# Optimization experiments

Hardware: AMD Instinct MI355X
Metric: run time of the kernel (lower is better)

Reference implementation:

```python
"""Two-layer hybrid post-norm decoder trunk (causal).

Layer 0 (even): one combined input projection whose columns are split between
  an mLSTM matrix-memory head group (4 heads, chunkwise-parallel, stabilised) and a
  multi-head latent attention head group (4 heads, low-rank q / kv, decoupled rotary key).
  Head-group outputs are concatenated and mapped by one output projection.
Layer 1 (odd): multi-scale causal average-pooling mixer (windows 2/4/8/16 over four
  channel groups, pool minus token), per-group linear map, per-channel scale.
Every layer: gated MLP with causal depthwise conv (width 3) between up-projection and activation.
Residuals: x <- LayerNorm(alpha * x + sublayer(x)), alpha = (2*DEPTH)**0.25 (DeepNorm).

Inputs: x (BATCH, SEQ, D_MODEL) float32, positions (BATCH, SEQ) int32, plus weights.
Output: (BATCH, SEQ, D_MODEL).
"""
import jax, jax.numpy as jnp
from jax import lax
import numpy as np

D_MODEL = 1024
BATCH = 8
SEQ = 4096
DEPTH = 2

MLSTM_HEADS = 4
MLSTM_HEAD_DIM = D_MODEL // 8
MLSTM_WIDTH = MLSTM_HEADS * MLSTM_HEAD_DIM
MLSTM_CHUNK = 64
MLA_HEADS = 4
MLA_NOPE_DIM = D_MODEL // 8
MLA_ROPE_DIM = 64
MLA_V_DIM = D_MODEL // 8
MLA_Q_LORA = D_MODEL // 4
MLA_KV_LORA = D_MODEL // 8
MLA_WIDTH = MLA_HEADS * MLA_V_DIM
ROPE_THETA = 10000.0
ATTN_BLOCK = 128
POOL_WINDOWS = (2, 4, 8, 16)
POOL_GROUPS = len(POOL_WINDOWS)
POOL_GROUP_DIM = D_MODEL // POOL_GROUPS
FFN_DIM = ((8 * D_MODEL // 3 + 127) // 128) * 128
CONV_WIDTH = 3
LN_EPS = 1e-5
RMS_EPS = 1e-6
DEEPNORM_ALPHA = (2 * DEPTH) ** 0.25
DEEPNORM_BETA = (8 * DEPTH) ** -0.25
N_EVEN = (DEPTH + 1) // 2
N_ODD = DEPTH // 2
IN_SIZES = (MLSTM_WIDTH, MLSTM_WIDTH, MLSTM_WIDTH, MLSTM_WIDTH, MLSTM_HEADS, MLSTM_HEADS,
            MLA_Q_LORA, MLA_KV_LORA, MLA_ROPE_DIM)
IN_COLS = sum(IN_SIZES)


def layer_norm(x, g, b):
    xf = x.astype(jnp.float32)
    mu = jnp.mean(xf, axis=-1, keepdims=True)
    var = jnp.mean(jnp.square(xf - mu), axis=-1, keepdims=True)
    return ((xf - mu) * lax.rsqrt(var + LN_EPS) * g + b).astype(x.dtype)


def rms_norm(x, g):
    xf = x.astype(jnp.float32)
    return (xf * lax.rsqrt(jnp.mean(jnp.square(xf), axis=-1, keepdims=True) + RMS_EPS) * g).astype(x.dtype)


def rope_tables(positions):
    inv_freq = ROPE_THETA ** (-jnp.arange(0, MLA_ROPE_DIM, 2, dtype=jnp.float32) / MLA_ROPE_DIM)
    ang = positions.astype(jnp.float32)[..., None] * inv_freq
    return jnp.cos(ang), jnp.sin(ang)


def apply_rope(x, cos, sin):
    xf = x.astype(jnp.float32)
    x1, x2 = jnp.split(xf, 2, axis=-1)
    return jnp.concatenate([x1 * cos - x2 * sin, x2 * cos + x1 * sin], axis=-1).astype(x.dtype)


def mlstm_chunkwise(q, k, v, i_pre, f_pre):
    """Stabilised mLSTM, chunkwise-parallel. q,k,v (B,H,S,d); i_pre,f_pre (B,H,S).
    C_t = f_t C_{t-1} + i_t v_t k_t^T, n_t = f_t n_{t-1} + i_t k_t,
    h_t = C_t q_t / max(|n_t . q_t|, 1), i_t = exp(i_pre), f_t = sigmoid(f_pre);
    states are carried scaled by exp(-m_t) with running-max m_t."""
    B, H, S, d = q.shape
    L = MLSTM_CHUNK
    nc = S // L
    f32 = jnp.float32

    def chunks(t):
        return jnp.moveaxis(t.astype(f32).reshape(B, H, nc, L, *t.shape[3:]), 2, 0)

    qc, kc, vc = chunks(q), chunks(k), chunks(v)
    ic = chunks(i_pre)
    bc = jnp.cumsum(chunks(jax.nn.log_sigmoid(f_pre.astype(f32))), axis=-1)
    causal = jnp.tril(jnp.ones((L, L), dtype=bool))

    def step(carry, xs):
        C, n, m = carry
        q_, k_, v_, i_, b_ = xs
        D = jnp.where(causal, b_[..., :, None] - b_[..., None, :] + i_[..., None, :], -jnp.inf)
        inter = b_ + m[..., None]
        m_t = jnp.maximum(jnp.max(D, axis=-1), inter)
        A = jnp.einsum('bhtk,bhsk->bhts', q_, k_) * jnp.exp(D - m_t[..., None])
        sc = jnp.exp(inter - m_t)
        num = jnp.einsum('bhts,bhsv->bhtv', A, v_) + sc[..., None] * jnp.einsum('bhvk,bhtk->bhtv', C, q_)
        den = jnp.sum(A, axis=-1) + sc * jnp.einsum('bhk,bhtk->bht', n, q_)
        h = num / jnp.maximum(jnp.abs(den), jnp.exp(-m_t))[..., None]
        b_last = b_[..., -1]
        g = b_last[..., None] - b_ + i_
        m_new = jnp.maximum(b_last + m, jnp.max(g, axis=-1))
        w = jnp.exp(g - m_new[..., None])
        decay = jnp.exp(b_last + m - m_new)
        C = decay[..., None, None] * C + jnp.einsum('bhs,bhsv,bhsk->bhvk', w, v_, k_)
        n = decay[..., None] * n + jnp.einsum('bhs,bhsk->bhk', w, k_)
        return (C, n, m_new), h

    init = (jnp.zeros((B, H, d, d), f32), jnp.zeros((B, H, d), f32), jnp.zeros((B, H), f32))
    _, h = lax.scan(step, init, (qc, kc, vc, ic, bc))
    return jnp.moveaxis(h, 0, 2).reshape(B, H, S, d).astype(q.dtype)


def causal_attention_blocked(q, k, v):
    """Causal softmax attention swept over 128-query blocks. q,k (B,H,S,dk), v (B,H,S,dv)."""
    B, H, S, dk = q.shape
    nb = S // ATTN_BLOCK
    scale = dk ** -0.5
    qb = jnp.moveaxis(q.reshape(B, H, nb, ATTN_BLOCK, dk), 2, 0)
    key_pos = jnp.arange(S)

    def one_block(args):
        idx, qblk = args
        s = jnp.einsum('bhqd,bhkd->bhqk', qblk, k, preferred_element_type=jnp.float32) * scale
        q_pos = idx * ATTN_BLOCK + jnp.arange(ATTN_BLOCK)
        mask = key_pos[None, :] <= q_pos[:, None]
        p = jax.nn.softmax(jnp.where(mask, s, -jnp.inf), axis=-1)
        return jnp.einsum('bhqk,bhkd->bhqd', p.astype(v.dtype), v)

    o = lax.map(one_block, (jnp.arange(nb), qb))
    return jnp.moveaxis(o, 0, 2).reshape(B, H, S, v.shape[-1])


def hybrid_mixer(x, cos, sin, w_in, b_igate, b_fgate, mlstm_norm, q_norm, kv_norm, w_uq, w_ukv, w_out):
    B, S, _ = x.shape
    h = x @ w_in
    offs = np.cumsum(IN_SIZES)[:-1].tolist()
    q_m, k_m, v_m, o_m, i_pre, f_pre, c_q, c_kv, k_r = jnp.split(h, offs, axis=-1)

    def heads(t, nh):
        return t.reshape(B, S, nh, -1).transpose(0, 2, 1, 3)

    hm = mlstm_chunkwise(heads(q_m, MLSTM_HEADS),
                         heads(k_m, MLSTM_HEADS) * (MLSTM_HEAD_DIM ** -0.5),
                         heads(v_m, MLSTM_HEADS),
                         (i_pre + b_igate).transpose(0, 2, 1),
                         (f_pre + b_fgate).transpose(0, 2, 1))
    hm = rms_norm(hm.transpose(0, 2, 1, 3), mlstm_norm.reshape(MLSTM_HEADS, MLSTM_HEAD_DIM))
    y_m = (hm * jax.nn.sigmoid(o_m.reshape(B, S, MLSTM_HEADS, MLSTM_HEAD_DIM))).reshape(B, S, MLSTM_WIDTH)

    q = (rms_norm(c_q, q_norm) @ w_uq).reshape(B, S, MLA_HEADS, MLA_NOPE_DIM + MLA_ROPE_DIM)
    q_nope, q_rope = q[..., :MLA_NOPE_DIM], q[..., MLA_NOPE_DIM:]
    q_rope = apply_rope(q_rope, cos[:, :, None, :], sin[:, :, None, :])
    kv = (rms_norm(c_kv, kv_norm) @ w_ukv).reshape(B, S, MLA_HEADS, MLA_NOPE_DIM + MLA_V_DIM)
    k_nope, v = kv[..., :MLA_NOPE_DIM], kv[..., MLA_NOPE_DIM:]
    k_rope = jnp.broadcast_to(apply_rope(k_r, cos, sin)[:, :, None, :], (B, S, MLA_HEADS, MLA_ROPE_DIM))
    qh = jnp.concatenate([q_nope, q_rope], axis=-1).transpose(0, 2, 1, 3)
    kh = jnp.concatenate([k_nope, k_rope], axis=-1).transpose(0, 2, 1, 3)
    y_a = causal_attention_blocked(qh, kh, v.transpose(0, 2, 1, 3))
    y_a = y_a.transpose(0, 2, 1, 3).reshape(B, S, MLA_WIDTH)

    return jnp.concatenate([y_m, y_a], axis=-1) @ w_out


def pool_mixer(x, pool_w, layer_scale):
    B, S, D = x.shape
    xf = x.astype(jnp.float32)
    cs = jnp.concatenate([jnp.zeros((B, 1, D), jnp.float32), jnp.cumsum(xf, axis=1)], axis=1)
    t = jnp.arange(S)
    outs = []
    for g, w in enumerate(POOL_WINDOWS):
        sl = slice(g * POOL_GROUP_DIM, (g + 1) * POOL_GROUP_DIM)
        start = jnp.maximum(t + 1 - w, 0)
        csg = cs[..., sl]
        mean = (csg[:, 1:] - csg[:, start]) / (t + 1 - start).astype(jnp.float32)[:, None]
        outs.append(mean - xf[..., sl])
    pooled = jnp.stack(outs, axis=2).astype(x.dtype)
    y = jnp.einsum('bsgc,gcd->bsgd', pooled, pool_w).reshape(B, S, D)
    return y * layer_scale


def conv_ffn(x, w_up, conv_w, conv_b, w_down):
    S = x.shape[1]
    u = x @ w_up
    up = jnp.pad(u, ((0, 0), (CONV_WIDTH - 1, 0), (0, 0)))
    u = sum(up[:, j:j + S] * conv_w[j] for j in range(CONV_WIDTH)) + conv_b
    gate, val = jnp.split(u, 2, axis=-1)
    return (jax.nn.silu(gate) * val) @ w_down


def setup_inputs(seed: int = 0) -> dict:
    key = jax.random.key(seed)
    ks = jax.random.split(key, 24)
    f32 = jnp.float32

    def nrm(k, shape, scale):
        return jax.random.normal(k, shape, f32) * scale

    x = jax.random.normal(ks[0], (BATCH, SEQ, D_MODEL), f32)
    positions = (jnp.arange(SEQ, dtype=jnp.int32)[None, :]
                 + jax.random.randint(ks[1], (BATCH, 1), 0, 1024, dtype=jnp.int32))
    v_lo = 2 * MLSTM_WIDTH
    even_w_in = nrm(ks[2], (N_EVEN, D_MODEL, IN_COLS), D_MODEL ** -0.5)
    even_w_in = even_w_in.at[..., v_lo:v_lo + MLSTM_WIDTH].multiply(DEEPNORM_BETA)
    even_b_igate = -2.0 + nrm(ks[3], (N_EVEN, MLSTM_HEADS), 0.1)
    even_b_fgate = jnp.linspace(3.0, 6.0, MLSTM_HEADS, dtype=f32)[None] + nrm(ks[4], (N_EVEN, MLSTM_HEADS), 0.1)
    even_mlstm_norm = 1.0 + nrm(ks[5], (N_EVEN, MLSTM_WIDTH), 0.05)
    even_q_norm = 1.0 + nrm(ks[6], (N_EVEN, MLA_Q_LORA), 0.05)
    even_kv_norm = 1.0 + nrm(ks[7], (N_EVEN, MLA_KV_LORA), 0.05)
    even_w_uq = nrm(ks[8], (N_EVEN, MLA_Q_LORA, MLA_HEADS * (MLA_NOPE_DIM + MLA_ROPE_DIM)), MLA_Q_LORA ** -0.5)
    w_ukv = nrm(ks[9], (N_EVEN, MLA_KV_LORA, MLA_HEADS, MLA_NOPE_DIM + MLA_V_DIM), MLA_KV_LORA ** -0.5)
    even_w_ukv = w_ukv.at[..., MLA_NOPE_DIM:].multiply(DEEPNORM_BETA).reshape(N_EVEN, MLA_KV_LORA, -1)
    even_w_out = nrm(ks[10], (N_EVEN, MLSTM_WIDTH + MLA_WIDTH, D_MODEL), DEEPNORM_BETA * (MLSTM_WIDTH + MLA_WIDTH) ** -0.5)
    odd_pool_w = nrm(ks[11], (N_ODD, POOL_GROUPS, POOL_GROUP_DIM, POOL_GROUP_DIM), DEEPNORM_BETA * POOL_GROUP_DIM ** -0.5)
    odd_layer_scale = 1.0 + nrm(ks[12], (N_ODD, D_MODEL), 0.1)
    ffn_w_up = nrm(ks[13], (DEPTH, D_MODEL, 2 * FFN_DIM), DEEPNORM_BETA * D_MODEL ** -0.5)
    ffn_conv_w = nrm(ks[14], (DEPTH, CONV_WIDTH, 2 * FFN_DIM), CONV_WIDTH ** -0.5)
    ffn_conv_b = nrm(ks[15], (DEPTH, 2 * FFN_DIM), 0.02)
    ffn_w_down = nrm(ks[16], (DEPTH, FFN_DIM, D_MODEL), DEEPNORM_BETA * FFN_DIM ** -0.5)
    ln_mix_g = 1.0 + nrm(ks[17], (DEPTH, D_MODEL), 0.05)
    ln_mix_b = nrm(ks[18], (DEPTH, D_MODEL), 0.02)
    ln_ffn_g = 1.0 + nrm(ks[19], (DEPTH, D_MODEL), 0.05)
    ln_ffn_b = nrm(ks[20], (DEPTH, D_MODEL), 0.02)
    return {"x": x, "positions": positions,
            "even_w_in": even_w_in, "even_b_igate": even_b_igate, "even_b_fgate": even_b_fgate,
            "even_mlstm_norm": even_mlstm_norm, "even_q_norm": even_q_norm, "even_kv_norm": even_kv_norm,
            "even_w_uq": even_w_uq, "even_w_ukv": even_w_ukv, "even_w_out": even_w_out,
            "odd_pool_w": odd_pool_w, "odd_layer_scale": odd_layer_scale,
            "ffn_w_up": ffn_w_up, "ffn_conv_w": ffn_conv_w, "ffn_conv_b": ffn_conv_b, "ffn_w_down": ffn_w_down,
            "ln_mix_g": ln_mix_g, "ln_mix_b": ln_mix_b, "ln_ffn_g": ln_ffn_g, "ln_ffn_b": ln_ffn_b}


def reference(x, positions, even_w_in, even_b_igate, even_b_fgate, even_mlstm_norm, even_q_norm,
              even_kv_norm, even_w_uq, even_w_ukv, even_w_out, odd_pool_w, odd_layer_scale,
              ffn_w_up, ffn_conv_w, ffn_conv_b, ffn_w_down, ln_mix_g, ln_mix_b, ln_ffn_g, ln_ffn_b):
    cos, sin = rope_tables(positions)
    for layer in range(DEPTH):
        e = layer // 2
        if layer % 2 == 0:
            y = hybrid_mixer(x, cos, sin, even_w_in[e], even_b_igate[e], even_b_fgate[e],
                             even_mlstm_norm[e], even_q_norm[e], even_kv_norm[e],
                             even_w_uq[e], even_w_ukv[e], even_w_out[e])
        else:
            y = pool_mixer(x, odd_pool_w[e], odd_layer_scale[e])
        x = layer_norm(DEEPNORM_ALPHA * x + y, ln_mix_g[layer], ln_mix_b[layer])
        y = conv_ffn(x, ffn_w_up[layer], ffn_conv_w[layer], ffn_conv_b[layer], ffn_w_down[layer])
        x = layer_norm(DEEPNORM_ALPHA * x + y, ln_ffn_g[layer], ln_ffn_b[layer])
    return x
```

## Files before the change

### kernel.hip

```cpp
#include <hip/hip_runtime.h>
#include <cstdio>
#include <cstdint>

typedef unsigned short bf16_t;
typedef short bf16x8 __attribute__((ext_vector_type(8)));
typedef float f32x4 __attribute__((ext_vector_type(4)));

constexpr int NB = 8, SEQ = 4096, DM = 1024, T = NB * SEQ;
constexpr int IN_COLS = 2504, NIN = 2560;
constexpr int FF = 2816, FF2 = 5632;
constexpr float ALPHA = 1.4142135623730951f;
constexpr float LN_EPS = 1e-5f, RMS_EPS = 1e-6f;

constexpr size_t MiB = 1u << 20;
constexpr size_t WS_WIN = 0, WS_WUQ = 5 * MiB, WS_WUKV = 6 * MiB, WS_WOUT = 7 * MiB, WS_WPOOL = 9 * MiB, WS_WUP = 10 * MiB, WS_WDN = 32 * MiB;
constexpr size_t WS_CTL = 44 * MiB, WS_COS = 46 * MiB, WS_SIN = 50 * MiB, WS_GI = 54 * MiB, WS_GF = 54 * MiB + 512 * 1024, WS_SSQ = 55 * MiB;
constexpr size_t WS_KR = 56 * MiB, WS_CKV = 60 * MiB, WS_CQ = 68 * MiB, WS_XNB = 84 * MiB, WS_H1 = 148 * MiB, WS_KVB = 276 * MiB, WS_QA = 340 * MiB, WS_Y = 388 * MiB;
constexpr size_t WS_HS = 388 * MiB;
constexpr size_t WS_YS_A = 148 * MiB;
constexpr size_t WS_G = 148 * MiB;
constexpr size_t WS_UH = 324 * MiB;
constexpr size_t WS_YS_B = 324 * MiB;
constexpr size_t WS_PB = 148 * MiB;
constexpr size_t WS_YS_C = 212 * MiB;
constexpr size_t WS_END = 512 * MiB;

__device__ __forceinline__ unsigned f2bf(float f) { unsigned u = __builtin_bit_cast(unsigned, f); return (u + 0x7fffu + ((u >> 16) & 1u)) >> 16; }
__device__ __forceinline__ float bf2f(bf16_t b) { return __builtin_bit_cast(float, ((unsigned)b) << 16); }
__device__ __forceinline__ float wave_sum(float v) {
#pragma unroll
    for (int o = 1; o < 64; o <<= 1) v += __shfl_xor(v, o);
    return v;
}
__device__ __forceinline__ float sigmoidf_(float x) { return 1.f / (1.f + __expf(-x)); }

__host__ __device__ __forceinline__ int rope_dim_of_slot(int p) { const int g = p >> 3, i = p & 7; return (i < 4) ? (4 * g + i) : (32 + 4 * g + (i - 4)); }

__global__ void k_prep_win(const float* __restrict__ w, bf16_t* __restrict__ dst) {
    const size_t idx = (size_t)blockIdx.x * blockDim.x + threadIdx.x; if (idx >= (size_t)NIN * DM) return;
    const int n = (int)(idx / DM), k = (int)(idx % DM);
    int oc = -1; float sc = 1.f;
    if (n < 2048) { oc = n; if (n >= 512 && n < 1024) sc = 0.08838834764831845f; }
    else if (n < 2304) oc = 2056 + (n - 2048);
    else if (n < 2432) oc = 2312 + (n - 2304);
    else if (n < 2496) oc = 2440 + rope_dim_of_slot(n - 2432);
    else if (n < 2500) oc = 2048 + (n - 2496);
    else if (n < 2504) oc = 2052 + (n - 2500);
    const float v = (oc >= 0) ? w[(size_t)k * IN_COLS + oc] * sc : 0.f;
    dst[idx] = (bf16_t)f2bf(v);
}
__global__ void k_prep_wuq(const float* __restrict__ w, const float* __restrict__ g, bf16_t* __restrict__ dst) {
    const int idx = blockIdx.x * blockDim.x + threadIdx.x; if (idx >= 768 * 256) return;
    const int n = idx / 256, k = idx % 256, h = n / 192, d = n % 192;
    const int oc = h * 192 + (d < 128 ? d : 128 + rope_dim_of_slot(d - 128));
    dst[idx] = (bf16_t)f2bf(w[(size_t)k * 768 + oc] * g[k]);
}
__global__ void k_prep_wukv(const float* __restrict__ w, const float* __restrict__ g, bf16_t* __restrict__ dst) {
    const int idx = blockIdx.x * blockDim.x + threadIdx.x; if (idx >= 1024 * 128) return;
    const int n = idx / 128, k = idx % 128;
    dst[idx] = (bf16_t)f2bf(w[(size_t)k * 1024 + n] * g[k]);
}
__global__ void k_prep_tr(const float* __restrict__ w, bf16_t* __restrict__ dst, int K, int N) {
    const size_t idx = (size_t)blockIdx.x * blockDim.x + threadIdx.x; if (idx >= (size_t)K * N) return;
    const int n = (int)(idx / K), k = (int)(idx % K);
    dst[idx] = (bf16_t)f2bf(w[(size_t)k * N + n]);
}
__global__ void k_prep_wup(const float* __restrict__ w, bf16_t* __restrict__ dst) {
    const size_t idx = (size_t)blockIdx.x * blockDim.x + threadIdx.x; if (idx >= (size_t)FF2 * DM) return;
    const int p = (int)(idx / DM), k = (int)(idx % DM);
    const int pn = p >> 8, r = p & 255, oc = ((r >> 7) ? FF : 0) + 128 * pn + (r & 127);
    dst[idx] = (bf16_t)f2bf(w[(size_t)k * FF2 + oc]);
}
__global__ void k_prep_x(const float* __restrict__ x, bf16_t* __restrict__ xb) {
    const size_t idx = (size_t)blockIdx.x * blockDim.x + threadIdx.x; if (idx >= (size_t)T * DM / 4) return;
    const f32x4 v = ((const f32x4*)x)[idx];
    uint2 o; o.x = f2bf(v[0]) | (f2bf(v[1]) << 16); o.y = f2bf(v[2]) | (f2bf(v[3]) << 16);
    ((uint2*)xb)[idx] = o;
}
__device__ __forceinline__ void sincos_reduced(double r, double& s, double& c) {
    const double r2 = r * r;
    double ss = 1.0, cc = 1.0;
#pragma unroll
    for (int n = 27; n >= 3; n -= 2) ss = 1.0 - ss * r2 / (double)((n) * (n - 1));
#pragma unroll
    for (int n = 26; n >= 2; n -= 2) cc = 1.0 - cc * r2 / (double)((n) * (n - 1));
    s = r * ss; c = cc;
}
__global__ void k_prep_rope(const int* __restrict__ pos, float* __restrict__ cs, float* __restrict__ sn) {
    const int idx = blockIdx.x * blockDim.x + threadIdx.x; if (idx >= T * 32) return;
    const int t = idx >> 5, r = idx & 31;
    const float inv_freq = (float)pow(10000.0, -(double)r / 32.0);
    const float ang = (float)pos[t] * inv_freq;
    const double a = (double)ang;
    const double n = rint(a * 0.15915494309189535);
    double rr = fma(-n, 6.283185307179586, a); rr = fma(-n, 2.4492935982947064e-16, rr);
    double s, c; sincos_reduced(rr, s, c);
    cs[idx] = (float)c; sn[idx] = (float)s;
}

template <class Epi>
__global__ __launch_bounds__(256) void k_sgemm(const bf16_t* __restrict__ A, const bf16_t* __restrict__ Bt, Epi epi, int lda, int ldb, int M, int N, int K, int pad_) {
    const int wid = threadIdx.x >> 6, lane = threadIdx.x & 63, fr = lane & 15, fq = lane >> 4;
    const int nbn = N / 128, bm = blockIdx.x / nbn, bn = blockIdx.x % nbn;
    const int r0 = bm * 128 + (wid >> 1) * 64, c0 = bn * 128 + (wid & 1) * 64;
    f32x4 acc[4][4];
#pragma unroll
    for (int i = 0; i < 4; ++i)
#pragma unroll
        for (int j = 0; j < 4; ++j) acc[i][j] = (f32x4){0.f, 0.f, 0.f, 0.f};
    const bf16_t* ap = A + (size_t)(r0 + fr) * lda + fq * 8;
    const bf16_t* bp = Bt + (size_t)(c0 + fr) * ldb + fq * 8;
    for (int k0 = 0; k0 < K; k0 += 32) {
        bf16x8 a[4], b[4];
#pragma unroll
        for (int i = 0; i < 4; ++i) { a[i] = *(const bf16x8*)(ap + (size_t)(16 * i) * lda + k0); b[i] = *(const bf16x8*)(bp + (size_t)(16 * i) * ldb + k0); }
#pragma unroll
        for (int mi = 0; mi < 4; ++mi)
#pragma unroll
            for (int ni = 0; ni < 4; ++ni) acc[mi][ni] = __builtin_amdgcn_mfma_f32_16x16x32_bf16(a[mi], b[ni], acc[mi][ni], 0, 0, 0);
    }
#pragma unroll
    for (int mi = 0; mi < 4; ++mi)
#pragma unroll
        for (int ni = 0; ni < 4; ++ni)
#pragma unroll
            for (int j = 0; j < 4; ++j) epi(r0 + 16 * mi + 4 * fq + j, c0 + 16 * ni + fr, acc[mi][ni][j]);
}
struct EpiWin { bf16_t* H1; float* Hs; __device__ void operator()(int r, int c, float v) const { if (c < 2048) H1[(size_t)r * 2048 + c] = (bf16_t)f2bf(v); else Hs[(size_t)r * 512 + (c - 2048)] = v; } };
struct EpiRs { bf16_t* O; const float* ssq; int ldo; int which; float inv_n; int pad; __device__ void operator()(int r, int c, float v) const {
    const float* s = ssq + (size_t)r * 8 + which * 4; const float rs = rsqrtf(((s[0] + s[1]) + (s[2] + s[3])) * inv_n + RMS_EPS); O[(size_t)r * ldo + c] = (bf16_t)f2bf(v * rs); } };
struct EpiF32 { float* O; const float* cscale; int ldo; int coff; __device__ void operator()(int r, int c, float v) const { O[(size_t)r * ldo + coff + c] = cscale ? v * cscale[coff + c] : v; } };
struct EpiB16 { bf16_t* O; int ldo; int pad; __device__ void operator()(int r, int c, float v) const { O[(size_t)r * ldo + c] = (bf16_t)f2bf(v); } };

__global__ __launch_bounds__(256) void k_rowpass(const float* __restrict__ Hs, const float* __restrict__ cs, const float* __restrict__ sn, const float* __restrict__ b_i, const float* __restrict__ b_f,
                                               bf16_t* __restrict__ CQ, bf16_t* __restrict__ CKV, bf16_t* __restrict__ KR, float* __restrict__ SSQ, float* __restrict__ GI, float* __restrict__ GF) {
    const int row = blockIdx.x * 4 + (threadIdx.x >> 6), lane = threadIdx.x & 63; if (row >= T) return;
    const float* h = Hs + (size_t)row * 512;
    const f32x4 q = *(const f32x4*)(h + lane * 4);
    float sq = (q[0] * q[0] + q[1] * q[1]) + (q[2] * q[2] + q[3] * q[3]); sq = wave_sum(sq);
    { uint2 o; o.x = f2bf(q[0]) | (f2bf(q[1]) << 16); o.y = f2bf(q[2]) | (f2bf(q[3]) << 16); *(uint2*)(CQ + (size_t)row * 256 + lane * 4) = o; }
    float sk = 0.f;
    if (lane < 32) { const f32x4 kv = *(const f32x4*)(h + 256 + lane * 4); sk = (kv[0] * kv[0] + kv[1] * kv[1]) + (kv[2] * kv[2] + kv[3] * kv[3]);
        uint2 o; o.x = f2bf(kv[0]) | (f2bf(kv[1]) << 16); o.y = f2bf(kv[2]) | (f2bf(kv[3]) << 16); *(uint2*)(CKV + (size_t)row * 128 + lane * 4) = o; }
    sk = wave_sum(sk);
    if (lane < 8) SSQ[(size_t)row * 8 + lane] = (lane == 0) ? sq : (lane == 4 ? sk : 0.f);
    if (lane < 32) { const int r = lane, g = r >> 2, i = r & 3; const float x1 = h[384 + 8 * g + i], x2 = h[384 + 8 * g + 4 + i], c = cs[(size_t)row * 32 + r], s = sn[(size_t)row * 32 + r];
        KR[(size_t)row * 64 + 8 * g + i] = (bf16_t)f2bf(x1 * c - x2 * s); KR[(size_t)row * 64 + 8 * g + 4 + i] = (bf16_t)f2bf(x2 * c + x1 * s); }
    if (lane < 4) { GI[(size_t)row * 4 + lane] = h[448 + lane] + b_i[lane]; GF[(size_t)row * 4 + lane] = h[452 + lane] + b_f[lane]; }
}
__global__ void k_rope_q(bf16_t* __restrict__ QA, const float* __restrict__ cs, const float* __restrict__ sn) {
    const int idx = blockIdx.x * blockDim.x + threadIdx.x; if (idx >= T * 4 * 32) return;
    const int row = idx >> 7, h = (idx >> 5) & 3, r = idx & 31, g = r >> 2, i = r & 3;
    bf16_t* p = QA + (size_t)row * 768 + h * 192 + 128 + 8 * g + i;
    const float x1 = bf2f(p[0]), x2 = bf2f(p[4]), c = cs[(size_t)row * 32 + r], s = sn[(size_t)row * 32 + r];
    p[0] = (bf16_t)f2bf(x1 * c - x2 * s); p[4] = (bf16_t)f2bf(x2 * c + x1 * s);
}

__global__ __launch_bounds__(256) void k_attn_naive(const bf16_t* __restrict__ QA, const bf16_t* __restrict__ KVB, const bf16_t* __restrict__ KR, bf16_t* __restrict__ Y) {
    __shared__ unsigned Kt[64][97];
    __shared__ unsigned Vt[64][65];
    const int qblk = blockIdx.x % (SEQ / 64), bh = blockIdx.x / (SEQ / 64), b = bh >> 2, h = bh & 3;
    const int tid = threadIdx.x, qi = tid >> 2, part = tid & 3;
    const int qpos = qblk * 64 + qi; const size_t qrow = (size_t)b * SEQ + qpos;
    float q[48];
#pragma unroll
    for (int i = 0; i < 48; ++i) q[i] = bf2f(QA[qrow * 768 + h * 192 + part * 48 + i]);
    float o[32];
#pragma unroll
    for (int i = 0; i < 32; ++i) o[i] = 0.f;
    float m = -1e30f, l = 0.f;
    const float scale = 0.07216878364870322f;
    for (int kt = 0; kt <= qblk; ++kt) {
        __syncthreads();
        for (int e = tid; e < 64 * 96; e += 256) { const int j = e / 96, c = e % 96; const size_t krow = (size_t)b * SEQ + kt * 64 + j;
            unsigned v; if (c < 64) v = *(const unsigned*)(KVB + krow * 1024 + h * 256 + 2 * c); else v = *(const unsigned*)(KR + krow * 64 + 2 * (c - 64)); Kt[j][c] = v; }
        for (int e = tid; e < 64 * 64; e += 256) { const int j = e / 64, c = e % 64; const size_t krow = (size_t)b * SEQ + kt * 64 + j; Vt[j][c] = *(const unsigned*)(KVB + krow * 1024 + h * 256 + 128 + 2 * c); }
        __syncthreads();
        for (int j = 0; j < 64; ++j) {
            float s = 0.f;
#pragma unroll
            for (int i = 0; i < 24; ++i) { const unsigned w = Kt[j][part * 24 + i]; s += q[2 * i] * __builtin_bit_cast(float, w << 16) + q[2 * i + 1] * __builtin_bit_cast(float, w & 0xffff0000u); }
            s += __shfl_xor(s, 1); s += __shfl_xor(s, 2);
            s *= scale;
            if (kt * 64 + j > qpos) s = -__builtin_inff();
            const float mn = fmaxf(m, s), al = __expf(m - mn), p = __expf(s - mn);
            l = l * al + p; m = mn;
#pragma unroll
            for (int i = 0; i < 16; ++i) { const unsigned w = Vt[j][part * 16 + i]; o[2 * i] = o[2 * i] * al + p * __builtin_bit_cast(float, w << 16); o[2 * i + 1] = o[2 * i + 1] * al + p * __builtin_bit_cast(float, w & 0xffff0000u); }
        }
    }
    const float il = 1.f / l;
#pragma unroll
    for (int i = 0; i < 32; ++i) Y[qrow * 1024 + 512 + h * 128 + part * 32 + i] = (bf16_t)f2bf(o[i] * il);
}

__global__ __launch_bounds__(256) void k_mlstm_naive(const bf16_t* __restrict__ H1, const float* __restrict__ GI, const float* __restrict__ GF, const float* __restrict__ nw, bf16_t* __restrict__ Y) {
    __shared__ float qs[128], ks[128], vs[128], red[8];
    const int b = blockIdx.x >> 2, h = blockIdx.x & 3, tid = threadIdx.x, v = tid >> 1, kh = tid & 1, wid = tid >> 6, lane = tid & 63;
    float C[64];
#pragma unroll
    for (int i = 0; i < 64; ++i) C[i] = 0.f;
    float n = 0.f;
    const float gw = nw[h * 128 + v];
    for (int s = 0; s < SEQ; ++s) {
        const size_t row = (size_t)b * SEQ + s;
        if (tid < 128) { qs[tid] = bf2f(H1[row * 2048 + h * 128 + tid]); ks[tid] = bf2f(H1[row * 2048 + 512 + h * 128 + tid]); vs[tid] = bf2f(H1[row * 2048 + 1024 + h * 128 + tid]); }
        const float ig = __expf(GI[row * 4 + h]), fg = sigmoidf_(GF[row * 4 + h]);
        __syncthreads();
        const float vv = vs[v] * ig; float acc = 0.f;
#pragma unroll
        for (int i = 0; i < 64; ++i) { C[i] = fg * C[i] + vv * ks[64 * kh + i]; acc += C[i] * qs[64 * kh + i]; }
        acc += __shfl_xor(acc, 1);
        float dp = 0.f;
        if (tid < 128) { n = fg * n + ig * ks[tid]; dp = n * qs[tid]; }
        dp = wave_sum(dp);
        if (lane == 0) red[wid] = dp;
        __syncthreads();
        const float den = red[0] + red[1];
        const float hv = acc / fmaxf(fabsf(den), 1.f);
        float sq = (kh == 0) ? hv * hv : 0.f; sq = wave_sum(sq);
        if (lane == 0) red[4 + wid] = sq;
        __syncthreads();
        const float rs = rsqrtf(((red[4] + red[5]) + (red[6] + red[7])) * (1.f / 128.f) + RMS_EPS);
        if (kh == 0) { const float og = sigmoidf_(bf2f(H1[row * 2048 + 1536 + h * 128 + v])); Y[row * 1024 + h * 128 + v] = (bf16_t)f2bf(hv * rs * gw * og); }
    }
}

__global__ __launch_bounds__(256) void k_ln(const float* xin, const float* __restrict__ ys, const float* __restrict__ g, const float* __restrict__ bta, float* out, bf16_t* __restrict__ outb) {
    const int row = blockIdx.x * 4 + (threadIdx.x >> 6), lane = threadIdx.x & 63; if (row >= T) return;
    f32x4 v[4]; float s = 0.f;
#pragma unroll
    for (int j = 0; j < 4; ++j) { const f32x4 a = *(const f32x4*)(xin + (size_t)row * DM + j * 256 + lane * 4), y = *(const f32x4*)(ys + (size_t)row * DM + j * 256 + lane * 4); v[j] = a * ALPHA + y; s += (v[j][0] + v[j][1]) + (v[j][2] + v[j][3]); }
    const float mean = wave_sum(s) * (1.f / DM); float s2 = 0.f;
#pragma unroll
    for (int j = 0; j < 4; ++j) { v[j] = v[j] - mean; s2 += (v[j][0] * v[j][0] + v[j][1] * v[j][1]) + (v[j][2] * v[j][2] + v[j][3] * v[j][3]); }
    const float rstd = rsqrtf(wave_sum(s2) * (1.f / DM) + LN_EPS);
#pragma unroll
    for (int j = 0; j < 4; ++j) { const int c = j * 256 + lane * 4; const f32x4 gg = *(const f32x4*)(g + c), bb = *(const f32x4*)(bta + c); const f32x4 o = v[j] * rstd * gg + bb;
        *(f32x4*)(out + (size_t)row * DM + c) = o; uint2 w; w.x = f2bf(o[0]) | (f2bf(o[1]) << 16); w.y = f2bf(o[2]) | (f2bf(o[3]) << 16); *(uint2*)(outb + (size_t)row * DM + c) = w; }
}

__global__ void k_convact(const bf16_t* __restrict__ U, const float* __restrict__ cw, const float* __restrict__ cb, bf16_t* __restrict__ G, int row0, int pad_) {
    const size_t idx = (size_t)blockIdx.x * blockDim.x + threadIdx.x; if (idx >= (size_t)(T / 2) * FF) return;
    const int rl = (int)(idx / FF), c = (int)(idx % FF), row = row0 + rl, s = row % SEQ;
    const int pg = 256 * (c >> 7) + (c & 127), pv = pg + 128;
    float gate = cb[c], val = cb[FF + c];
#pragma unroll
    for (int j = 0; j < 3; ++j) { const int d = 2 - j; if (s - d >= 0) { gate += cw[j * FF2 + c] * bf2f(U[(size_t)(rl - d) * FF2 + pg]); val += cw[j * FF2 + FF + c] * bf2f(U[(size_t)(rl - d) * FF2 + pv]); } }
    G[(size_t)row * FF + c] = (bf16_t)f2bf(gate * sigmoidf_(gate) * val);
}
__global__ void k_pool(const float* __restrict__ X, bf16_t* __restrict__ PB) {
    const size_t idx = (size_t)blockIdx.x * blockDim.x + threadIdx.x; if (idx >= (size_t)T * DM) return;
    const int row = (int)(idx / DM), ch = (int)(idx % DM), s = row % SEQ, w = 2 << (ch >> 8), cnt = (s + 1 < w) ? s + 1 : w;
    float sum = 0.f; for (int j = 0; j < cnt; ++j) sum += X[(size_t)(row - j) * DM + ch];
    PB[idx] = (bf16_t)f2bf(sum / (float)cnt - X[idx]);
}

namespace pg8 {
#define PG8_LAS __attribute__((address_space(3)))
typedef unsigned u32x4 __attribute__((ext_vector_type(4)));
typedef unsigned u32x2 __attribute__((ext_vector_type(2)));
constexpr int BM = 256, BK = 64, HALF = 128, HTB = HALF * BK * 2  , STAGE_BYTES = 8 * HTB, NXCD = 8, WGM = 8;
__host__ __device__ __forceinline__ int lds_byte(int r, int c) { const int st = (r >> 4) * 2 + (c >> 5), rr = r & 15, cc = c & 31, ob = rr * 64 + cc * 2; return st * 1024 + (ob ^ (((ob >> 9) & 1) << 5)); }
__host__ __device__ __forceinline__ void stage_rc(int b, int& R, int& C) { const int st = b / 1024, sb = b % 1024, swz = sb ^ (((sb >> 9) & 1) << 5); R = (st >> 1) * 16 + swz / 64; C = (st & 1) * 32 + (swz % 64) / 2; }
__host__ __device__ __forceinline__ int perm32(int rho) { const int n = rho >> 4, i = rho & 15; return 8 * (i >> 2) + 4 * n + (i & 3); }

struct Unit { int pm, pn; };
struct Gemm { const bf16_t* A; const bf16_t* Bt; int K, lda, ldb, a_pn_off; };
struct StaticOrder {
    int nM, nN, nwg, G, c;
    __host__ __device__ void init(int nM_, int nN_, int G_, int c_) { nM = nM_; nN = nN_; nwg = nM * nN; G = G_; c = c_; }
    __host__ __device__ bool next(int i, Unit& u) const {
        const long L = (long)i * G + c; if (L >= nwg) return false;
        int wgid = (int)L; { const int q = nwg / NXCD, r = nwg % NXCD, xcd = wgid % NXCD, off = wgid / NXCD; wgid = (xcd < r ? xcd * (q + 1) : r * (q + 1) + (xcd - r) * q) + off; }
        const int nig = WGM * nN, gid = wgid / nig, fm = gid * WGM, gsz = (nM - fm) < WGM ? (nM - fm) : WGM;
        u.pm = fm + ((wgid % nig) % gsz); u.pn = (wgid % nig) / gsz; return true;
    }
    __device__ __forceinline__ void a_ready(const Unit&) const {}
    __device__ __forceinline__ void done(const Unit&) const {}
};
struct AMapStd  { static constexpr int HROWS = 128; __device__ static __forceinline__ int slot_row(int R) { return R; } __device__ static __forceinline__ long tile_row0(int pm) { return 256L * pm; } };
struct AMapConv { static constexpr int HROWS = 64;  __device__ static __forceinline__ int slot_row(int R) { return (R >> 6) * 126 + (R & 63); } __device__ static __forceinline__ long tile_row0(int pm) { return 252L * pm - 2; } };

__device__ __forceinline__ unsigned cvt_pk_bf16(float lo, float hi) { unsigned r; asm volatile("v_cvt_pk_bf16_f32 %0, %1, %2" : "=v"(r) : "v"(lo), "v"(hi)); return r; }
__device__ __forceinline__ u32x4 pack8(const f32x4& a, const f32x4& b) { u32x4 w; w.x = cvt_pk_bf16(a[0], a[1]); w.y = cvt_pk_bf16(a[2], a[3]); w.z = cvt_pk_bf16(b[0], b[1]); w.w = cvt_pk_bf16(b[2], b[3]); return w; }

template <class Epi, class Sched, class AMap, bool ALIGN_EPI, bool SP2>
__device__ __forceinline__ void gemm_phase(PG8_LAS unsigned char* lds, const Gemm g, const Sched& S, const Epi& E) {
    int tid_ = threadIdx.x; asm volatile("" : "+v"(tid_));
    const int tid = tid_, wid = __builtin_amdgcn_readfirstlane(tid >> 6), lane = tid & 63, wr = wid >> 2, wc = wid & 3, fr = lane & 15, fq = lane >> 4;
    const int K = g.K, nt = K / BK;
    unsigned voffA[2], voffB[2];
#pragma unroll
    for (int i = 0; i < 2; ++i) { int R, C; stage_rc(tid * 16 + i * 8192, R, C); const int Rb = Epi::PERM ? ((R & ~31) + perm32(R & 31)) : R;
        voffA[i] = (unsigned)(AMap::slot_row(R) * g.lda + C) * 2u; voffB[i] = (unsigned)(Rb * g.ldb + C) * 2u; }
    const size_t kstep = (size_t)(BK * 2);
    const size_t hstepA = (size_t)AMap::HROWS * g.lda * 2, hstepB = (size_t)HALF * g.ldb * 2, tstepB = 2 * hstepB;
    const unsigned ldsw = (unsigned)wid * 1024u;
    const int aoff = lds_byte(wr * 64 + fr, fq * 8), boff = lds_byte(wc * 32 + fr, fq * 8);
#define PG8_SA(b, h) (((b) * 2 + (h)) * HTB)
#define PG8_SB(b, h) ((4 + (b) * 2 + (h)) * HTB)
#define PG8_STAGE(bufoff, gbase, voff) do { _Pragma("unroll") for (int _i = 0; _i < 2; ++_i) \
        __builtin_amdgcn_global_load_lds((const unsigned*)((const char*)(gbase) + (voff)[_i]), (PG8_LAS unsigned*)(lds + (bufoff) + ldsw + _i * 8192), 16, 0, 0); } while (0)
#define PG8_LDA(dst, b, h) do { _Pragma("unroll") for (int m = 0; m < 4; ++m) _Pragma("unroll") for (int k = 0; k < 2; ++k) dst[m][k] = *(const PG8_LAS bf16x8*)(lds + PG8_SA(b, h) + aoff + m * 2048 + k * 1024); } while (0)
#define PG8_LDB(dst, b, h) do { _Pragma("unroll") for (int n = 0; n < 2; ++n) _Pragma("unroll") for (int k = 0; k < 2; ++k) dst[n][k] = *(const PG8_LAS bf16x8*)(lds + PG8_SB(b, h) + boff + n * 2048 + k * 1024); } while (0)
#define PG8_MMA(ai, bj, At, Bt) do { __builtin_amdgcn_s_setprio(1); _Pragma("unroll") for (int m = 0; m < 4; ++m) _Pragma("unroll") for (int n = 0; n < 2; ++n) _Pragma("unroll") for (int k = 0; k < 2; ++k) \
        acc[ai][bj][m][n] = __builtin_amdgcn_mfma_f32_16x16x32_bf16(Bt[n][k], At[m][k], acc[ai][bj][m][n], 0, 0, 0); __builtin_amdgcn_s_setprio(0); } while (0)
#define PG8_WAIT_V(n) asm volatile("s_waitcnt vmcnt(" #n ")" ::: "memory")
#define PG8_WAIT_L(n) asm volatile("s_waitcnt lgkmcnt(" #n ")" ::: "memory")
#define PG8_BAR __builtin_amdgcn_s_barrier()
#define PG8_SCHED __builtin_amdgcn_sched_barrier(0)
#define PG8_ABASE(u_) ((const char*)g.A + (AMap::tile_row0((u_).pm) * (long)g.lda) * 2 + (long)(u_).pn * g.a_pn_off)
#define PG8_BBASE(u_) ((const char*)g.Bt + (size_t)(u_).pn * tstepB)
    Unit cur, nxt; int ui = 0;
    if (!S.next(0, cur)) return;
    f32x4 acc[2][2][4][2];
#pragma unroll
    for (int a = 0; a < 2; ++a)
#pragma unroll
        for (int b = 0; b < 2; ++b)
#pragma unroll
            for (int m = 0; m < 4; ++m)
#pragma unroll
                for (int n = 0; n < 2; ++n) acc[a][b][m][n] = (f32x4){0.f, 0.f, 0.f, 0.f};
    bf16x8 At[4][2], B0[2][2], B1[2][2];
    const char* cA = PG8_ABASE(cur); const char* cB = PG8_BBASE(cur);
    S.a_ready(cur);
    if constexpr (SP2) {
        PG8_STAGE(PG8_SB(0, 0), cB, voffB); PG8_STAGE(PG8_SB(0, 1), cB + hstepB, voffB); PG8_STAGE(PG8_SA(0, 0), cA, voffA); PG8_STAGE(PG8_SA(0, 1), cA + hstepA, voffA);
        if (wr == 1) PG8_BAR;
        PG8_WAIT_V(2); PG8_BAR;
        PG8_STAGE(PG8_SB(1, 0), cB + kstep, voffB); PG8_STAGE(PG8_SA(1, 0), cA + kstep, voffA); PG8_STAGE(PG8_SB(1, 1), cB + hstepB + kstep, voffB);
        PG8_WAIT_V(6); PG8_BAR;
    } else {
        PG8_STAGE(PG8_SB(0, 0), cB, voffB); PG8_STAGE(PG8_SA(0, 0), cA, voffA); PG8_STAGE(PG8_SB(0, 1), cB + hstepB, voffB); PG8_STAGE(PG8_SA(0, 1), cA + hstepA, voffA);
        if (wr == 1) PG8_BAR;
        PG8_WAIT_V(4); PG8_BAR;
        PG8_STAGE(PG8_SB(1, 0), cB + kstep, voffB); PG8_STAGE(PG8_SA(1, 0), cA + kstep, voffA); PG8_STAGE(PG8_SB(1, 1), cB + hstepB + kstep, voffB);
        PG8_WAIT_V(6); PG8_BAR;
    }
    for (;;) {
        const bool has_next = S.next(ui + 1, nxt);
        const char* nA = has_next ? PG8_ABASE(nxt) : cA; const char* nB = has_next ? PG8_BBASE(nxt) : cB;
        for (int t = 0; t < nt; t += 2) {
            const bool last = (t == nt - 2);
            const char* a1 = cA + (size_t)(t + 1) * kstep;
            const char* a2 = last ? nA : cA + (size_t)(t + 2) * kstep; const char* b2 = last ? nB : cB + (size_t)(t + 2) * kstep;
            const char* a3 = a2 + kstep; const char* b3 = b2 + kstep;
            if (last && has_next) S.a_ready(nxt);
            if constexpr (SP2) {
            PG8_LDB(B0, 0, 0); PG8_LDB(B1, 0, 1); PG8_SCHED; PG8_LDA(At, 0, 0); PG8_STAGE(PG8_SA(1, 1), a1 + hstepA, voffA);
            PG8_WAIT_V(8); PG8_WAIT_L(0); PG8_BAR; PG8_MMA(0, 0, At, B0); PG8_MMA(0, 1, At, B1); PG8_BAR; PG8_SCHED;
            PG8_LDA(At, 0, 1); PG8_STAGE(PG8_SB(0, 0), b2, voffB); PG8_STAGE(PG8_SB(0, 1), b2 + hstepB, voffB); PG8_STAGE(PG8_SA(0, 0), a2, voffA);
            PG8_WAIT_V(8); PG8_WAIT_L(0); PG8_BAR; PG8_MMA(1, 0, At, B0); PG8_MMA(1, 1, At, B1); PG8_BAR; PG8_SCHED;
            PG8_LDB(B0, 1, 0); PG8_LDB(B1, 1, 1); PG8_SCHED; PG8_LDA(At, 1, 0); PG8_STAGE(PG8_SA(0, 1), a2 + hstepA, voffA);
            PG8_WAIT_V(8); PG8_WAIT_L(0); PG8_BAR; PG8_MMA(0, 0, At, B0); PG8_MMA(0, 1, At, B1); PG8_BAR; PG8_SCHED;
            PG8_LDA(At, 1, 1); PG8_STAGE(PG8_SB(1, 0), b3, voffB); PG8_STAGE(PG8_SB(1, 1), b3 + hstepB, voffB); PG8_STAGE(PG8_SA(1, 0), a3, voffA);
            PG8_WAIT_V(8); PG8_WAIT_L(0); PG8_BAR; PG8_MMA(1, 0, At, B0); PG8_MMA(1, 1, At, B1); PG8_BAR; PG8_SCHED;
            } else {
            PG8_LDB(B0, 0, 0); PG8_SCHED; PG8_LDA(At, 0, 0); PG8_STAGE(PG8_SA(1, 1), a1 + hstepA, voffA);
            PG8_WAIT_L(8); PG8_BAR; PG8_WAIT_L(0); PG8_MMA(0, 0, At, B0); PG8_BAR; PG8_SCHED;
            PG8_LDB(B1, 0, 1); PG8_STAGE(PG8_SB(0, 0), b2, voffB);
            PG8_BAR; PG8_WAIT_L(0); PG8_MMA(0, 1, At, B1); PG8_BAR;
            PG8_LDA(At, 0, 1); PG8_STAGE(PG8_SA(0, 0), a2, voffA);
            PG8_BAR; PG8_WAIT_L(0); PG8_MMA(1, 0, At, B0); PG8_BAR; PG8_SCHED;
            PG8_STAGE(PG8_SB(0, 1), b2 + hstepB, voffB);
            PG8_WAIT_V(6); PG8_BAR; PG8_MMA(1, 1, At, B1); PG8_BAR;
            PG8_LDB(B0, 1, 0); PG8_SCHED; PG8_LDA(At, 1, 0); PG8_STAGE(PG8_SA(0, 1), a2 + hstepA, voffA);
            PG8_WAIT_L(8); PG8_BAR; PG8_WAIT_L(0); PG8_MMA(0, 0, At, B0); PG8_BAR; PG8_SCHED;
            PG8_LDB(B1, 1, 1); PG8_STAGE(PG8_SB(1, 0), b3, voffB);
            PG8_BAR; PG8_WAIT_L(0); PG8_MMA(0, 1, At, B1); PG8_BAR;
            PG8_LDA(At, 1, 1); PG8_STAGE(PG8_SA(1, 0), a3, voffA);
            PG8_BAR; PG8_WAIT_L(0); PG8_MMA(1, 0, At, B0); PG8_BAR; PG8_SCHED;
            PG8_STAGE(PG8_SB(1, 1), b3 + hstepB, voffB);
            PG8_WAIT_V(6); PG8_BAR; PG8_MMA(1, 1, At, B1); PG8_BAR;
            }
        }
        if constexpr (ALIGN_EPI) { if (wr == 0) PG8_BAR; }
        if constexpr (!Epi::AFTER_DRAIN) { E(acc, cur, wr, wc, fr, fq); S.done(cur); }
        if (!has_next) break;
#pragma unroll
        for (int a = 0; a < 2; ++a)
#pragma unroll
            for (int b = 0; b < 2; ++b)
#pragma unroll
                for (int m = 0; m < 4; ++m)
#pragma unroll
                    for (int n = 0; n < 2; ++n) acc[a][b][m][n] = (f32x4){0.f, 0.f, 0.f, 0.f};
        cur = nxt; cA = nA; cB = nB; ++ui;
        if constexpr (ALIGN_EPI) { if (wr == 1) PG8_BAR; }
    }
    PG8_WAIT_V(0);
    if constexpr (!ALIGN_EPI) { if (wr == 0) PG8_BAR; }
    PG8_BAR;
    if constexpr (Epi::AFTER_DRAIN) { E.fused(acc, cur, wr, wc, fr, fq, lds, wid, lane); S.done(cur); }
#undef PG8_SA
#undef PG8_SB
#undef PG8_STAGE
#undef PG8_LDA
#undef PG8_LDB
#undef PG8_MMA
#undef PG8_WAIT_V
#undef PG8_WAIT_L
#undef PG8_BAR
#undef PG8_SCHED
#undef PG8_ABASE
#undef PG8_BBASE
}

struct EpiWin { static constexpr bool PERM = true, AFTER_DRAIN = false;
    bf16_t* H1; bf16_t* CQ; bf16_t* CKV; bf16_t* KR; float* SSQ; float* GI; float* GF; const float* COS; const float* SIN; const float* b_i; const float* b_f;
    __device__ __forceinline__ void operator()(const f32x4 (&acc)[2][2][4][2], const Unit& u, int wr, int wc, int fr, int fq) const {
        const int row0 = u.pm * BM + wr * 64 + fr;
        if (u.pn < 8) {
#pragma unroll
            for (int ai = 0; ai < 2; ++ai)
#pragma unroll
                for (int m = 0; m < 4; ++m) { bf16_t* rowp = H1 + (size_t)(row0 + ai * HALF + m * 16) * 2048 + u.pn * BM + wc * 32 + 8 * fq;
#pragma unroll
                    for (int bj = 0; bj < 2; ++bj) *(u32x4*)(rowp + bj * HALF) = pack8(acc[ai][bj][m][0], acc[ai][bj][m][1]); }
        } else if (u.pn == 8) {
#pragma unroll
            for (int ai = 0; ai < 2; ++ai)
#pragma unroll
                for (int m = 0; m < 4; ++m) { const size_t row = (size_t)(row0 + ai * HALF + m * 16); float s = 0.f;
#pragma unroll
                    for (int bj = 0; bj < 2; ++bj)
#pragma unroll
                        for (int n = 0; n < 2; ++n) { const f32x4 x = acc[ai][bj][m][n]; s += (x[0] * x[0] + x[1] * x[1]) + (x[2] * x[2] + x[3] * x[3]); }
                    s += __shfl_xor(s, 16); s += __shfl_xor(s, 32);
                    if (fq == 0) SSQ[row * 8 + wc] = s;
#pragma unroll
                    for (int bj = 0; bj < 2; ++bj) *(u32x4*)(CQ + row * 256 + bj * HALF + wc * 32 + 8 * fq) = pack8(acc[ai][bj][m][0], acc[ai][bj][m][1]); }
        } else {
            f32x4 bi = *(const f32x4*)b_i, bf = *(const f32x4*)b_f;
#pragma unroll
            for (int ai = 0; ai < 2; ++ai)
#pragma unroll
                for (int m = 0; m < 4; ++m) { const size_t row = (size_t)(row0 + ai * HALF + m * 16);
                    const f32x4 x0 = acc[ai][0][m][0], x1 = acc[ai][0][m][1];
                    float s = ((x0[0] * x0[0] + x0[1] * x0[1]) + (x0[2] * x0[2] + x0[3] * x0[3])) + ((x1[0] * x1[0] + x1[1] * x1[1]) + (x1[2] * x1[2] + x1[3] * x1[3]));
                    s += __shfl_xor(s, 16); s += __shfl_xor(s, 32);
                    if (fq == 0) SSQ[row * 8 + 4 + wc] = s;
                    *(u32x4*)(CKV + row * 128 + wc * 32 + 8 * fq) = pack8(x0, x1);
                    const f32x4 a = acc[ai][1][m][0], b = acc[ai][1][m][1];
                    if (wc < 2) { const int g = 4 * wc + fq; const f32x4 c = *(const f32x4*)(COS + row * 32 + 4 * g), sn = *(const f32x4*)(SIN + row * 32 + 4 * g);
                        *(u32x4*)(KR + row * 64 + 8 * g) = pack8(a * c - b * sn, b * c + a * sn); }
                    else if (wc == 2 && fq == 0) { *(f32x4*)(GI + row * 4) = a + bi; *(f32x4*)(GF + row * 4) = b + bf; } }
        }
    }
};
struct EpiUq { static constexpr bool PERM = true, AFTER_DRAIN = false;
    bf16_t* QA; const float* SSQ; const float* COS; const float* SIN;
    __device__ __forceinline__ void operator()(const f32x4 (&acc)[2][2][4][2], const Unit& u, int wr, int wc, int fr, int fq) const {
        const int row0 = u.pm * BM + wr * 64 + fr;
#pragma unroll
        for (int ai = 0; ai < 2; ++ai)
#pragma unroll
            for (int m = 0; m < 4; ++m) { const size_t row = (size_t)(row0 + ai * HALF + m * 16); const f32x4 s4 = *(const f32x4*)(SSQ + row * 8);
                const float rs = rsqrtf(((s4[0] + s4[1]) + (s4[2] + s4[3])) * (1.f / 256.f) + RMS_EPS);
#pragma unroll
                for (int bj = 0; bj < 2; ++bj) { const int c = u.pn * BM + bj * HALF + wc * 32 + 8 * fq, d = c % 192;
                    f32x4 v0 = acc[ai][bj][m][0] * rs, v1 = acc[ai][bj][m][1] * rs;
                    if (d >= 128) { const int g = (d - 128) >> 3; const f32x4 cc = *(const f32x4*)(COS + row * 32 + 4 * g), sn = *(const f32x4*)(SIN + row * 32 + 4 * g);
                        const f32x4 o0 = v0 * cc - v1 * sn, o1 = v1 * cc + v0 * sn; v0 = o0; v1 = o1; }
                    *(u32x4*)(QA + row * 768 + c) = pack8(v0, v1); }
                asm volatile("" ::: "memory"); }
    }
};
struct EpiUkv { static constexpr bool PERM = true, AFTER_DRAIN = false;
    bf16_t* KVB; const float* SSQ;
    __device__ __forceinline__ void operator()(const f32x4 (&acc)[2][2][4][2], const Unit& u, int wr, int wc, int fr, int fq) const {
        const int row0 = u.pm * BM + wr * 64 + fr;
#pragma unroll
        for (int ai = 0; ai < 2; ++ai)
#pragma unroll
            for (int m = 0; m < 4; ++m) { const size_t row = (size_t)(row0 + ai * HALF + m * 16); const f32x4 s4 = *(const f32x4*)(SSQ + row * 8 + 4);
                const float rs = rsqrtf(((s4[0] + s4[1]) + (s4[2] + s4[3])) * (1.f / 128.f) + RMS_EPS);
#pragma unroll
                for (int bj = 0; bj < 2; ++bj) *(u32x4*)(KVB + row * 1024 + u.pn * BM + bj * HALF + wc * 32 + 8 * fq) = pack8(acc[ai][bj][m][0] * rs, acc[ai][bj][m][1] * rs);
                asm volatile("" ::: "memory"); }
    }
};

struct EpiF32 { static constexpr bool PERM = false, AFTER_DRAIN = false;
    float* C; const float* cscale; int ldc; int pad;
    __device__ __forceinline__ void operator()(const f32x4 (&acc)[2][2][4][2], const Unit& u, int wr, int wc, int fr, int fq) const {
        const int row0 = u.pm * BM + wr * 64 + fr, col0 = u.pn * BM + wc * 32 + 4 * fq;
        f32x4 sc[2][2];
#pragma unroll
        for (int bj = 0; bj < 2; ++bj)
#pragma unroll
            for (int n = 0; n < 2; ++n) sc[bj][n] = cscale ? *(const f32x4*)(cscale + col0 + bj * HALF + n * 16) : (f32x4){1.f, 1.f, 1.f, 1.f};
#pragma unroll
        for (int ai = 0; ai < 2; ++ai)
#pragma unroll
            for (int m = 0; m < 4; ++m) { float* rowp = C + (size_t)(row0 + ai * HALF + m * 16) * ldc + col0;
#pragma unroll
                for (int bj = 0; bj < 2; ++bj)
#pragma unroll
                    for (int n = 0; n < 2; ++n) *(f32x4*)(rowp + bj * HALF + n * 16) = acc[ai][bj][m][n] * sc[bj][n]; }
    }
};
template <int N> __device__ __forceinline__ float dpp_rows_back(float cur, float prevblk) {
    const int old = __builtin_amdgcn_update_dpp(0, __builtin_bit_cast(int, prevblk), 0x100 + (16 - N), 0xf, 0xf, true);
    return __builtin_bit_cast(float, __builtin_amdgcn_update_dpp(old, __builtin_bit_cast(int, cur), 0x110 + N, 0xf, 0xf, false));
}
template <int N> __device__ __forceinline__ f32x4 dpp_rows_back4(const f32x4& cur, const f32x4& prevblk) {
    f32x4 r; r[0] = dpp_rows_back<N>(cur[0], prevblk[0]); r[1] = dpp_rows_back<N>(cur[1], prevblk[1]); r[2] = dpp_rows_back<N>(cur[2], prevblk[2]); r[3] = dpp_rows_back<N>(cur[3], prevblk[3]); return r; }
struct EpiConv { static constexpr bool PERM = true, AFTER_DRAIN = false;
    bf16_t* G; const float* cw; const float* cb;
    __device__ __forceinline__ void operator()(const f32x4 (&acc)[2][2][4][2], const Unit& u, int wr, int wc, int fr, int fq) const {
        const long rowb = 252L * u.pm - 2 + 126 * wr;
        const int cg = 128 * u.pn + 32 * wc + 8 * fq;
        const bool has_start = ((rowb + 127) >> 12) != ((rowb - 1) >> 12);
#pragma unroll
        for (int n = 0; n < 2; ++n) {
            const int c = cg + 4 * n;
            const f32x4 wg0 = *(const f32x4*)(cw + c), wg1 = *(const f32x4*)(cw + FF2 + c), wg2 = *(const f32x4*)(cw + 2 * FF2 + c), bg = *(const f32x4*)(cb + c);
            const f32x4 wv0 = *(const f32x4*)(cw + FF + c), wv1 = *(const f32x4*)(cw + FF2 + FF + c), wv2 = *(const f32x4*)(cw + 2 * FF2 + FF + c), bv = *(const f32x4*)(cb + FF + c);
            f32x4 pg = acc[0][0][0][n], pv = acc[0][1][0][n];
#pragma unroll
            for (int ai = 0; ai < 2; ++ai)
#pragma unroll
                for (int m = 0; m < 4; ++m) {
                    const f32x4 ug = acc[ai][0][m][n], uv = acc[ai][1][m][n];
                    f32x4 g1 = dpp_rows_back4<1>(ug, pg), g2 = dpp_rows_back4<2>(ug, pg), v1 = dpp_rows_back4<1>(uv, pv), v2 = dpp_rows_back4<2>(uv, pv);
                    pg = ug; pv = uv;
                    const int j = 64 * ai + 16 * m + fr; const long row = rowb + j;
                    if (has_start) { const int sq = (int)(row & 4095); const f32x4 z = {0.f, 0.f, 0.f, 0.f};
                        if (sq == 0) { g1 = z; v1 = z; } if (sq <= 1) { g2 = z; v2 = z; } }
                    const f32x4 gate = bg + wg0 * g2 + wg1 * g1 + wg2 * ug, val = bv + wv0 * v2 + wv1 * v1 + wv2 * uv;
                    f32x4 o;
#pragma unroll
                    for (int i = 0; i < 4; ++i) o[i] = gate[i] * __builtin_amdgcn_rcpf(1.f + __expf(-gate[i])) * val[i];
                    if (j >= 2 && row < T) { u32x2 w; w.x = cvt_pk_bf16(o[0], o[1]); w.y = cvt_pk_bf16(o[2], o[3]); *(u32x2*)(G + (size_t)row * FF + c) = w; }
                }
        }
    }
};
}

#define LAS __attribute__((address_space(3)))
typedef unsigned v4u __attribute__((ext_vector_type(4)));
constexpr int MK_THREADS = 512, MK_LDS = 131072 + 4096;
struct Args { const void* in[21]; float* out; unsigned char* ws; int ph_lo, ph_hi; };
__device__ __forceinline__ unsigned pk2(float lo, float hi) { return f2bf(lo) | (f2bf(hi) << 16); }

struct MapId  { __device__ int src(int n) const { return n; } __device__ float scale(int) const { return 1.f; } };
struct MapWin { __device__ int src(int n) const { if (n < 2048) return n; if (n < 2304) return 2056 + (n - 2048); if (n < 2432) return 2312 + (n - 2304); if (n < 2496) return 2440 + rope_dim_of_slot(n - 2432);
                    if (n < 2500) return 2048 + (n - 2496); if (n < 2504) return 2052 + (n - 2500); return -1; }
                __device__ float scale(int n) const { return (n >= 512 && n < 1024) ? 0.08838834764831845f : 1.f; } };
struct MapUq  { __device__ int src(int n) const { const int h = n / 192, d = n % 192; return h * 192 + (d < 128 ? d : 128 + rope_dim_of_slot(d - 128)); } __device__ float scale(int) const { return 1.f; } };
struct MapWup { __device__ int src(int p) const { const int pn = p >> 8, r = p & 255; return ((r >> 7) ? FF : 0) + 128 * pn + (r & 127); } __device__ float scale(int) const { return 1.f; } };
template <class Map>
__device__ __forceinline__ void tr_item(const float* __restrict__ W, int Nsrc, int K, bf16_t* __restrict__ WT, const float* __restrict__ kscale, LAS float* scr, int item, int nblk, int lane, const Map map) {
    const int kb = item / nblk, nb = item % nblk, k0 = 64 * kb, n0 = 32 * nb;
    const int oc = map.src(n0 + (lane & 31)); const float cs = map.scale(n0 + (lane & 31));
#pragma unroll 8
    for (int i = 0; i < 32; ++i) { const int kk = 2 * i + (lane >> 5); float v = (oc >= 0) ? W[(size_t)(k0 + kk) * Nsrc + oc] * cs : 0.f; if (kscale) v *= kscale[k0 + kk]; scr[kk * 33 + (lane & 31)] = v; }
    asm volatile("s_waitcnt lgkmcnt(0)" ::: "memory");
    const int c = lane & 7;
#pragma unroll
    for (int j = 0; j < 4; ++j) { const int n = (lane >> 3) + 8 * j; const LAS float* s = scr + (8 * c) * 33 + n;
        v4u o; o.x = pk2(s[0 * 33], s[1 * 33]); o.y = pk2(s[2 * 33], s[3 * 33]); o.z = pk2(s[4 * 33], s[5 * 33]); o.w = pk2(s[6 * 33], s[7 * 33]);
        *(v4u*)(WT + (size_t)(n0 + n) * K + k0 + 8 * c) = o; }
    asm volatile("s_waitcnt lgkmcnt(0)" ::: "memory");
}
struct WsPtrs { bf16_t *Win_t, *Wuq_t, *Wukv_t, *Wout_t, *Wpool_t, *Wup_t, *Wdn_t, *KR, *CKV, *CQ, *XNB, *H1, *KVB, *QA, *Y; float *COS, *SIN, *GI, *GF, *SSQ; };
__host__ __device__ __forceinline__ WsPtrs ws_ptrs(unsigned char* ws) { WsPtrs p;
    p.Win_t = (bf16_t*)(ws + WS_WIN); p.Wuq_t = (bf16_t*)(ws + WS_WUQ); p.Wukv_t = (bf16_t*)(ws + WS_WUKV); p.Wout_t = (bf16_t*)(ws + WS_WOUT); p.Wpool_t = (bf16_t*)(ws + WS_WPOOL); p.Wup_t = (bf16_t*)(ws + WS_WUP); p.Wdn_t = (bf16_t*)(ws + WS_WDN);
    p.KR = (bf16_t*)(ws + WS_KR); p.CKV = (bf16_t*)(ws + WS_CKV); p.CQ = (bf16_t*)(ws + WS_CQ); p.XNB = (bf16_t*)(ws + WS_XNB); p.H1 = (bf16_t*)(ws + WS_H1); p.KVB = (bf16_t*)(ws + WS_KVB); p.QA = (bf16_t*)(ws + WS_QA); p.Y = (bf16_t*)(ws + WS_Y);
    p.COS = (float*)(ws + WS_COS); p.SIN = (float*)(ws + WS_SIN); p.GI = (float*)(ws + WS_GI); p.GF = (float*)(ws + WS_GF); p.SSQ = (float*)(ws + WS_SSQ); return p; }

__device__ __forceinline__ void p0_prologue(const Args& a, const WsPtrs& P, LAS unsigned char* lds) {
    int tid_ = threadIdx.x; asm volatile("" : "+v"(tid_));
    const int tid = tid_, lane = tid & 63, wave = __builtin_amdgcn_readfirstlane(tid >> 6);
    LAS float* scr = (LAS float*)(lds + wave * 16384);
    const int gw = blockIdx.x * 8 + wave, NGW = gridDim.x * 8;
    const float *w_in = (const float*)a.in[2], *qnorm = (const float*)a.in[6], *kvnorm = (const float*)a.in[7], *w_uq = (const float*)a.in[8], *w_ukv = (const float*)a.in[9], *w_out = (const float*)a.in[10], *pool_w = (const float*)a.in[11];
    const float *w_up = (const float*)a.in[13], *w_dn = (const float*)a.in[16];
    constexpr int I_IN = 16 * 80, I_UQ = 4 * 24, I_UKV = 2 * 32, I_OUT = 16 * 32, I_POOL = 4 * 8, I_UP = 16 * 176, I_DN = 44 * 32;
    constexpr int NITEMS = I_IN + I_UQ + I_UKV + I_OUT + 4 * I_POOL + 2 * I_UP + 2 * I_DN;
    for (int it = gw; it < NITEMS; it += NGW) {
        int r = it;
        if (r < I_IN) { tr_item(w_in, IN_COLS, DM, P.Win_t, nullptr, scr, r, 80, lane, MapWin{}); continue; } r -= I_IN;
        if (r < I_UQ) { tr_item(w_uq, 768, 256, P.Wuq_t, qnorm, scr, r, 24, lane, MapUq{}); continue; } r -= I_UQ;
        if (r < I_UKV) { tr_item(w_ukv, 1024, 128, P.Wukv_t, kvnorm, scr, r, 32, lane, MapId{}); continue; } r -= I_UKV;
        if (r < I_OUT) { tr_item(w_out, DM, DM, P.Wout_t, nullptr, scr, r, 32, lane, MapId{}); continue; } r -= I_OUT;
        if (r < 4 * I_POOL) { const int g = r / I_POOL; tr_item(pool_w + (size_t)g * 65536, 256, 256, P.Wpool_t + (size_t)g * 65536, nullptr, scr, r % I_POOL, 8, lane, MapId{}); continue; } r -= 4 * I_POOL;
        if (r < 2 * I_UP) { const int l = r / I_UP; tr_item(w_up + (size_t)l * DM * FF2, FF2, DM, P.Wup_t + (size_t)l * FF2 * DM, nullptr, scr, r % I_UP, 176, lane, MapWup{}); continue; } r -= 2 * I_UP;
        { const int l = r / I_DN; tr_item(w_dn + (size_t)l * FF * DM, DM, FF, P.Wdn_t + (size_t)l * DM * FF, nullptr, scr, r % I_DN, 32, lane, MapId{}); }
    }
    const size_t gt = (size_t)blockIdx.x * MK_THREADS + tid, NGT = (size_t)gridDim.x * MK_THREADS;
    const float* x = (const float*)a.in[0];
    for (size_t i = gt; i < (size_t)T * DM / 4; i += NGT) { const f32x4 v = ((const f32x4*)x)[i]; uint2 o; o.x = pk2(v[0], v[1]); o.y = pk2(v[2], v[3]); ((uint2*)P.XNB)[i] = o; }
    const int* pos = (const int*)a.in[1];
    for (size_t i = gt; i < (size_t)T * 32; i += NGT) { const int t = (int)(i >> 5), r = (int)(i & 31);
        const float inv_freq = (float)pow(10000.0, -(double)r / 32.0); const float ang = (float)pos[t] * inv_freq; const double ad = (double)ang;
        const double n = rint(ad * 0.15915494309189535); double rr = fma(-n, 6.283185307179586, ad); rr = fma(-n, 2.4492935982947064e-16, rr);
        double s, c; sincos_reduced(rr, s, c); P.COS[i] = (float)c; P.SIN[i] = (float)s; }
}


__device__ __forceinline__ void ln_phase(const float* xin, const float* __restrict__ ys, const float* __restrict__ g, const float* __restrict__ bta, float* out, bf16_t* __restrict__ outb) {
    int tid_ = threadIdx.x; asm volatile("" : "+v"(tid_));
    const int lane = tid_ & 63, gw = blockIdx.x * 8 + (tid_ >> 6), NGW = gridDim.x * 8;
    f32x4 gg[4], bb[4];
#pragma unroll
    for (int j = 0; j < 4; ++j) { gg[j] = *(const f32x4*)(g + j * 256 + lane * 4); bb[j] = *(const f32x4*)(bta + j * 256 + lane * 4); }
    for (int row = gw; row < T; row += NGW) {
        f32x4 v[4]; float s = 0.f;
#pragma unroll
        for (int j = 0; j < 4; ++j) { const f32x4 x4 = *(const f32x4*)(xin + (size_t)row * DM + j * 256 + lane * 4), y4 = *(const f32x4*)(ys + (size_t)row * DM + j * 256 + lane * 4); v[j] = x4 * ALPHA + y4; s += (v[j][0] + v[j][1]) + (v[j][2] + v[j][3]); }
        const float mean = wave_sum(s) * (1.f / DM); float s2 = 0.f;
#pragma unroll
        for (int j = 0; j < 4; ++j) { v[j] = v[j] - mean; s2 += (v[j][0] * v[j][0] + v[j][1] * v[j][1]) + (v[j][2] * v[j][2] + v[j][3] * v[j][3]); }
        const float rstd = rsqrtf(wave_sum(s2) * (1.f / DM) + LN_EPS);
#pragma unroll
        for (int j = 0; j < 4; ++j) { const int c = j * 256 + lane * 4; const f32x4 o = v[j] * rstd * gg[j] + bb[j];
            *(f32x4*)(out + (size_t)row * DM + c) = o; uint2 w; w.x = pk2(o[0], o[1]); w.y = pk2(o[2], o[3]); *(uint2*)(outb + (size_t)row * DM + c) = w; }
    }
}
__device__ __forceinline__ void pool_phase(const float* __restrict__ X, bf16_t* __restrict__ PB) {
    int tid_ = threadIdx.x; asm volatile("" : "+v"(tid_));
    const size_t gt = (size_t)blockIdx.x * MK_THREADS + tid_, NGT = (size_t)gridDim.x * MK_THREADS;
    for (size_t i = gt; i < (size_t)T * DM / 4; i += NGT) {
        const int row = (int)(i >> 8), c4 = (int)(i & 255), s = row & (SEQ - 1), w = 2 << (c4 >> 6), cnt = (s + 1 < w) ? s + 1 : w;
        const f32x4 x0 = *(const f32x4*)(X + (size_t)row * DM + c4 * 4); f32x4 sum = x0;
        for (int j = 1; j < cnt; ++j) sum = sum + *(const f32x4*)(X + (size_t)(row - j) * DM + c4 * 4);
        const f32x4 o = sum * (1.f / (float)cnt) - x0;
        uint2 wv; wv.x = pk2(o[0], o[1]); wv.y = pk2(o[2], o[3]); *(uint2*)(PB + (size_t)row * DM + c4 * 4) = wv;
    }
}

template <bool COOP>
__global__ void __launch_bounds__(MK_THREADS, 2) mk_fwd(Args a) {
    extern __shared__ __attribute__((aligned(16))) unsigned char lds_raw[];
    LAS unsigned char* lds = (LAS unsigned char*)lds_raw;
    const WsPtrs P = ws_ptrs(a.ws);
    const int lo = a.ph_lo, hi = a.ph_hi, G = gridDim.x;
#define IN(k) (lo <= (k) && (k) < hi)
    if (IN(0)) { p0_prologue(a, P, lds); __syncthreads(); }
    if (IN(1)) {
        pg8::Gemm g{P.XNB, P.Win_t, DM, DM, DM, 0}; pg8::StaticOrder S; S.init(T / 256, NIN / 256, G, (int)blockIdx.x);
        pg8::EpiWin E{P.H1, P.CQ, P.CKV, P.KR, P.SSQ, P.GI, P.GF, P.COS, P.SIN, (const float*)a.in[3], (const float*)a.in[4]};
        pg8::gemm_phase<pg8::EpiWin, pg8::StaticOrder, pg8::AMapStd, true, true>(lds, g, S, E);
    }
    if (IN(2)) {
        { pg8::Gemm g{P.CQ, P.Wuq_t, 256, 256, 256, 0}; pg8::StaticOrder S; S.init(T / 256, 3, G, (int)blockIdx.x);
          pg8::EpiUq E{P.QA, P.SSQ, P.COS, P.SIN};
          pg8::gemm_phase<pg8::EpiUq, pg8::StaticOrder, pg8::AMapStd, true, true>(lds, g, S, E); }
        { pg8::Gemm g{P.CKV, P.Wukv_t, 128, 128, 128, 0}; pg8::StaticOrder S; S.init(T / 256, 4, G, (int)blockIdx.x);
          pg8::EpiUkv E{P.KVB, P.SSQ};
          pg8::gemm_phase<pg8::EpiUkv, pg8::StaticOrder, pg8::AMapStd, true, true>(lds, g, S, E); }
    }
    if (IN(3)) {
        pg8::Gemm g{P.Y, P.Wout_t, DM, DM, DM, 0}; pg8::StaticOrder S; S.init(T / 256, 4, G, (int)blockIdx.x);
        pg8::EpiF32 E{(float*)(a.ws + WS_YS_A), nullptr, DM, 0};
        pg8::gemm_phase<pg8::EpiF32, pg8::StaticOrder, pg8::AMapStd, true, true>(lds, g, S, E);
    }
    if (IN(4)) ln_phase((const float*)a.in[0], (const float*)(a.ws + WS_YS_A), (const float*)a.in[17], (const float*)a.in[18], a.out, P.XNB);
#pragma unroll 1
    for (int l = 0; l < 2; ++l) {
        const int pb = 5 + 6 * l;
        if (l == 1) {
            if (IN(8)) pool_phase(a.out, (bf16_t*)(a.ws + WS_PB));
            if (IN(9)) { pg8::Gemm g{(const bf16_t*)(a.ws + WS_PB), P.Wpool_t, 256, DM, 256, 512}; pg8::StaticOrder S; S.init(T / 256, 4, G, (int)blockIdx.x);
                pg8::EpiF32 E{(float*)(a.ws + WS_YS_C), (const float*)a.in[12], DM, 0};
                pg8::gemm_phase<pg8::EpiF32, pg8::StaticOrder, pg8::AMapStd, true, true>(lds, g, S, E); }
            if (IN(10)) ln_phase(a.out, (const float*)(a.ws + WS_YS_C), (const float*)a.in[17] + DM, (const float*)a.in[18] + DM, a.out, P.XNB);
        }
        if (IN(pb)) {
            pg8::Gemm g{P.XNB, P.Wup_t + (size_t)l * FF2 * DM, DM, DM, DM, 0}; pg8::StaticOrder S; S.init(131, 22, G, (int)blockIdx.x);
            pg8::EpiConv E{(bf16_t*)(a.ws + WS_G), (const float*)a.in[14] + (size_t)l * 3 * FF2, (const float*)a.in[15] + (size_t)l * FF2};
            pg8::gemm_phase<pg8::EpiConv, pg8::StaticOrder, pg8::AMapConv, true, true>(lds, g, S, E);
        }
        if (IN(pb + 1)) {
            pg8::Gemm g{(const bf16_t*)(a.ws + WS_G), P.Wdn_t + (size_t)l * DM * FF, FF, FF, FF, 0}; pg8::StaticOrder S; S.init(T / 256, 4, G, (int)blockIdx.x);
            pg8::EpiF32 E{(float*)(a.ws + WS_YS_B), nullptr, DM, 0};
            pg8::gemm_phase<pg8::EpiF32, pg8::StaticOrder, pg8::AMapStd, true, true>(lds, g, S, E);
        }
        if (IN(pb + 2)) ln_phase(a.out, (const float*)(a.ws + WS_YS_B), (const float*)a.in[19] + (size_t)l * DM, (const float*)a.in[20] + (size_t)l * DM, a.out, P.XNB);
    }
#undef IN
}
namespace att {
constexpr int DK = 192, DV = 128, NW = 8, QBLK = 32, KVBLK = 64, QB = NW * QBLK;
constexpr int LQ = 768, LKN = 1024, LKR = 64, LV = 1024, LO = 1024;
constexpr int SHM_V = KVBLK * DV * 2, SHM_K = KVBLK * DK * 2;
constexpr int LDS_BYTES = 2 * SHM_V + 2 * SHM_K + NW * 64 * 4;
constexpr float SCALE = 0.07216878364870322f;
constexpr float THR = 8.f;
typedef short s16x4 __attribute__((ext_vector_type(4)));
typedef float f32x16 __attribute__((ext_vector_type(16)));
typedef unsigned u32x4 __attribute__((ext_vector_type(4)));
#define KSWZ(row, colB) ((row) * 384 + ((colB) ^ (((row) & 7) << 4)))
#define SBAR() __builtin_amdgcn_sched_barrier(0)
__device__ __forceinline__ int v_st(int k, int c) { const int kk = (k & ~0xC) | ((k & 4) << 1) | ((k & 8) >> 1); return ((kk >> 3) * 4 + (c >> 5)) * 512 + ((kk & 7) * 32 + (c & 31)) * 2; }
__device__ __forceinline__ int v_rd_base(int lane) { return ((lane & 3) << 3) | (((lane >> 2) & 3) << 6) | (((lane >> 4) & 1) << 5) | (((lane >> 5) & 1) << 8); }
constexpr int v_rd_off(int d0, int ks, int half) { return d0 * 512 + ks * 4096 + half * 2048; }
__device__ __forceinline__ int crow(int r, int hi) { return (r & 3) + 8 * (r >> 2) + 4 * hi; }
__device__ __forceinline__ unsigned cvtpk(float lo, float hi) { unsigned r; asm volatile("v_cvt_pk_bf16_f32 %0, %1, %2" : "=v"(r) : "v"(lo), "v"(hi)); return r; }
__device__ __forceinline__ bf16x8 load8(const bf16_t* p) { return *reinterpret_cast<const bf16x8*>(p); }
__device__ __forceinline__ void mask_tile(f32x16& p0, f32x16& p1, int dq) {
    const float NEG = -__builtin_inff();
#pragma unroll
    for (int r = 0; r < 16; ++r) { const int c = (r & 3) + 8 * (r >> 2); if (dq - c < 0) p0[r] = NEG; if (dq - c - 32 < 0) p1[r] = NEG; }
}
__device__ __forceinline__ void partialSM(f32x16& p0, f32x16& p1, float& m_reg, float& mn, float& alpha) {
    float pmax = p0[0];
#pragma unroll
    for (int r = 1; r < 16; ++r) pmax = fmaxf(pmax, p0[r]);
#pragma unroll
    for (int r = 0; r < 16; ++r) pmax = fmaxf(pmax, p1[r]);
    { auto rr = __builtin_amdgcn_permlane32_swap(__float_as_uint(pmax), __float_as_uint(pmax), false, false); pmax = fmaxf(__uint_as_float(rr[0]), __uint_as_float(rr[1])); }
    constexpr float C2 = 1.4426950408889634f * SCALE;
    if (__builtin_expect(__all((pmax - m_reg) * SCALE <= THR), 1)) { mn = m_reg; alpha = 1.f; }
    else { mn = fmaxf(m_reg, pmax); alpha = __builtin_amdgcn_exp2f((m_reg - mn) * C2); m_reg = mn; }
    const float mnL = -mn * C2;
#pragma unroll
    for (int r = 0; r < 16; ++r) p0[r] = fmaf(p0[r], C2, mnL);
#pragma unroll
    for (int r = 0; r < 16; ++r) p1[r] = fmaf(p1[r], C2, mnL);
#pragma unroll
    for (int r = 0; r < 16; ++r) p0[r] = __builtin_amdgcn_exp2f(p0[r]);
}
__device__ __forceinline__ void finishSM(f32x16& p0, f32x16& p1, float alpha, float& l_reg, bf16x8& pa0, bf16x8& pa1, bf16x8& pa2, bf16x8& pa3) {
#pragma unroll
    for (int r = 0; r < 16; ++r) p1[r] = __builtin_amdgcn_exp2f(p1[r]);
    float ps = 0;
#pragma unroll
    for (int r = 0; r < 16; ++r) ps += p0[r];
#pragma unroll
    for (int r = 0; r < 16; ++r) ps += p1[r];
    { auto rr = __builtin_amdgcn_permlane32_swap(__float_as_uint(ps), __float_as_uint(ps), false, false); ps = __uint_as_float(rr[0]) + __uint_as_float(rr[1]); }
    l_reg = l_reg * alpha + ps;
#define PK4(P, B_, OUT) do { unsigned a0 = cvtpk(P[B_+0], P[B_+1]), a1 = cvtpk(P[B_+2], P[B_+3]);                          \
        unsigned b0 = cvtpk(P[B_+4], P[B_+5]), b1 = cvtpk(P[B_+6], P[B_+7]);                                             \
        auto r0 = __builtin_amdgcn_permlane32_swap(a0, b0, false, false); auto r1 = __builtin_amdgcn_permlane32_swap(a1, b1, false, false); \
        u32x4 w = {r0[0], r1[0], r0[1], r1[1]}; OUT = *reinterpret_cast<bf16x8*>(&w); } while (0)
    PK4(p0, 0, pa0); PK4(p0, 8, pa1); PK4(p1, 0, pa2); PK4(p1, 8, pa3);
#undef PK4
}
template <int KB>
__device__ __forceinline__ void qkt(f32x16& p0, f32x16& p1, const char* K_lds, int r32, int hi, const bf16x8* qr) {
    p0 = f32x16{}; p1 = f32x16{};
    const char* kb[4];
#pragma unroll
    for (int dd = 0; dd < 4; ++dd) kb[dd] = K_lds + KB * SHM_K + KSWZ(r32, (dd * 16 + hi * 8) * 2);
#pragma unroll
    for (int d0 = 0; d0 < 12; ++d0) { const char* a = kb[d0 & 3] + (d0 >> 2) * 128;
        bf16x8 b0 = *reinterpret_cast<const bf16x8*>(a);
        bf16x8 b1 = *reinterpret_cast<const bf16x8*>(a + 32 * 384);
        p0 = __builtin_amdgcn_mfma_f32_32x32x16_bf16(b0, qr[d0], p0, 0, 0, 0);
        p1 = __builtin_amdgcn_mfma_f32_32x32x16_bf16(b1, qr[d0], p1, 0, 0, 0); }
}
template <int VB>
__device__ __forceinline__ void pv_tile(f32x16* o, int vb0, bf16x8 pa0, bf16x8 pa1, bf16x8 pa2, bf16x8 pa3) {
#define TRRD(dst, off) asm volatile("ds_read_b64_tr_b16 %0, %1 offset:%2" : "=&v"(dst) : "v"(vb0), "i"(off) : "memory")
#define PV_D0(d0) do { s16x4 l0, l1, l2, l3, h0, h1, h2, h3; constexpr int b_ = VB * SHM_V + v_rd_off(d0, 0, 0); \
        TRRD(l0, b_); TRRD(h0, b_ + 2048); TRRD(l1, b_ + 4096); TRRD(h1, b_ + 6144); TRRD(l2, b_ + 8192); TRRD(h2, b_ + 10240); TRRD(l3, b_ + 12288); TRRD(h3, b_ + 14336); \
        asm volatile("s_waitcnt lgkmcnt(0)" ::: "memory"); SBAR();   \
        o[d0] = __builtin_amdgcn_mfma_f32_32x32x16_bf16(pa0, (bf16x8){l0[0], l0[1], l0[2], l0[3], h0[0], h0[1], h0[2], h0[3]}, o[d0], 0, 0, 0);   \
        o[d0] = __builtin_amdgcn_mfma_f32_32x32x16_bf16(pa1, (bf16x8){l1[0], l1[1], l1[2], l1[3], h1[0], h1[1], h1[2], h1[3]}, o[d0], 0, 0, 0);   \
        o[d0] = __builtin_amdgcn_mfma_f32_32x32x16_bf16(pa2, (bf16x8){l2[0], l2[1], l2[2], l2[3], h2[0], h2[1], h2[2], h2[3]}, o[d0], 0, 0, 0);   \
        o[d0] = __builtin_amdgcn_mfma_f32_32x32x16_bf16(pa3, (bf16x8){l3[0], l3[1], l3[2], l3[3], h3[0], h3[1], h3[2], h3[3]}, o[d0], 0, 0, 0); } while (0)
    PV_D0(0); PV_D0(1); PV_D0(2); PV_D0(3);
#undef PV_D0
#undef TRRD
}
struct BlockRef { const bf16_t* Q; const bf16_t* Kn; const bf16_t* Kr; const bf16_t* V; bf16_t* O; int P0; };
#define VMW() asm volatile("s_waitcnt vmcnt(0)" ::: "memory")
#define SLOAD_H(R_, k0) do { st_v0 = load8((R_).V + (size_t)((k0) + sr) * LV + sc); st_v1 = load8((R_).V + (size_t)((k0) + 32 + sr) * LV + sc);              \
                             st_k0 = load8((R_).Kn + (size_t)((k0) + sr) * LKN + sc); st_k1 = load8((R_).Kn + (size_t)((k0) + 32 + sr) * LKN + sc); \
                             st_k2 = load8((R_).Kr + (size_t)((k0) + rr_) * LKR + 8 * cr_); } while (0)
#define SWRITE_H(bf) do { *(bf16x8*)(V_lds + (bf) * SHM_V + vst0) = st_v0; *(bf16x8*)(V_lds + (bf) * SHM_V + vst1) = st_v1; \
                          *(bf16x8*)(K_lds + (bf) * SHM_K + kws) = st_k0; *(bf16x8*)(K_lds + (bf) * SHM_K + kws + 32 * 384) = st_k1; *(bf16x8*)(K_lds + (bf) * SHM_K + kwr) = st_k2; } while (0)
__device__ __forceinline__ void attn_block(const BlockRef& cur, char* lds) {
    int tid_ = threadIdx.x; asm volatile("" : "+v"(tid_));
    const int tid = tid_, wid = __builtin_amdgcn_readfirstlane(tid >> 6), lane = tid & 63, r32 = lane & 31, hi = lane >> 5;
    const int NT = (cur.P0 + QB - 1) / KVBLK + 1;
    const int qlo = cur.P0 + wid * QBLK, qm = qlo + r32 - 4 * hi;
    char* V_lds = lds; char* K_lds = lds + 2 * SHM_V;
    float* ws = (float*)(lds + 2 * SHM_V + 2 * SHM_K) + wid * 64; float* li_l = ws, * al_l = ws + 32;
    float m_reg = -1e30f, l_reg = 0; f32x16 o[4] = {};
    const int sr = tid >> 4, sc = (tid & 15) * 8, rr_ = tid >> 3, cr_ = tid & 7, vst0 = v_st(sr, sc), vst1 = v_st(32 + sr, sc), kws = KSWZ(sr, sc * 2), kwr = KSWZ(rr_, 256 + 16 * cr_);
    const int vb0 = (int)(uintptr_t)V_lds + v_rd_base(lane);
    bf16x8 qr[12]; bf16x8 st_v0, st_v1, st_k0, st_k1, st_k2;
#pragma unroll
    for (int d0 = 0; d0 < 12; ++d0) qr[d0] = load8(cur.Q + (size_t)(wid * QBLK + r32) * LQ + d0 * 16 + hi * 8);
    SLOAD_H(cur, 0); VMW(); SWRITE_H(0);
    __syncthreads();
#define STEP(t, BUF) do { f32x16 p0, p1; float mn, alpha; bf16x8 pa0, pa1, pa2, pa3;                                         \
        if ((t) + 1 < NT) { SLOAD_H(cur, ((t) + 1) * KVBLK); SBAR(); }                                                           \
        qkt<BUF>(p0, p1, K_lds, r32, hi, qr);                                                                                  \
        { const int kb_ = (t) * KVBLK; if (kb_ + KVBLK - 1 > qlo) mask_tile(p0, p1, qm - kb_); }                                \
        partialSM(p0, p1, m_reg, mn, alpha); finishSM(p0, p1, alpha, l_reg, pa0, pa1, pa2, pa3);                                \
        if (__any(alpha < 1.f)) { if (hi == 0) al_l[r32] = alpha; asm volatile("s_waitcnt lgkmcnt(0)" ::: "memory");            \
            for (int d_ = 0; d_ < 4; ++d_) for (int r = 0; r < 16; ++r) o[d_][r] *= al_l[crow(r, hi)]; }                          \
        SBAR(); pv_tile<BUF>(o, vb0, pa0, pa1, pa2, pa3);                                                                       \
        if ((t) + 1 < NT) { VMW(); SWRITE_H((BUF) ^ 1); }                                                                        \
        __syncthreads(); } while (0)
    for (int t = 0; t < NT; t += 2) { STEP(t, 0); STEP(t + 1, 1); }
#undef STEP
    if (hi == 0) li_l[r32] = l_reg; asm volatile("s_waitcnt lgkmcnt(0)" ::: "memory");
    float rli[16];
#pragma unroll
    for (int r = 0; r < 16; ++r) rli[r] = __builtin_amdgcn_rcpf(li_l[crow(r, hi)]);
    bf16_t* Ow = cur.O + (size_t)(wid * QBLK) * LO;
#pragma unroll
    for (int r = 0; r < 16; ++r) { const int orow = crow(r, hi);
#pragma unroll
        for (int d0 = 0; d0 < 4; ++d0) { const float v = o[d0][r] * rli[r]; const float vn = __shfl_xor(v, 1);
            if ((r32 & 1) == 0) *(unsigned*)(Ow + (size_t)orow * LO + d0 * 32 + r32) = cvtpk(v, vn); } }
    __syncthreads();
}
#undef VMW
#undef SLOAD_H
#undef SWRITE_H
#undef KSWZ
#undef SBAR
__device__ __forceinline__ BlockRef block_ref(int bh, int qb, const bf16_t* QA, const bf16_t* KVB, const bf16_t* KR, bf16_t* Y) {
    const int b = bh >> 2, h = bh & 3; const size_t row0 = (size_t)b * SEQ; BlockRef r;
    r.Q = QA + (row0 + (size_t)qb * QB) * LQ + h * DK; r.Kn = KVB + row0 * LKN + h * 256; r.Kr = KR + row0 * LKR; r.V = KVB + row0 * LV + h * 256 + 128;
    r.O = Y + (row0 + (size_t)qb * QB) * LO + 512 + h * DV; r.P0 = qb * QB; return r;
}
__device__ __forceinline__ void attn_phase(char* lds, const bf16_t* QA, const bf16_t* KVB, const bf16_t* KR, bf16_t* Y, int first_item, int item_stride, int n_items) {
    for (int L = first_item; L < n_items; L += item_stride) {
        attn_block(block_ref(L >> 3, L & 7, QA, KVB, KR, Y), lds);
        attn_block(block_ref(L >> 3, 15 - (L & 7), QA, KVB, KR, Y), lds);
    }
}
}
__global__ void __launch_bounds__(512, 2) k_attn_fast(const bf16_t* QA, const bf16_t* KVB, const bf16_t* KR, bf16_t* Y) {
    extern __shared__ __attribute__((aligned(16))) char lds_attn[];
    att::attn_phase(lds_attn, QA, KVB, KR, Y, (int)blockIdx.x, (int)gridDim.x, 256);
}
namespace mls {
constexpr int TILE = 16384, TAB0 = 131072;
constexpr int T_A = 0, T_M = 256, T_SC = 512, T_EM = 768, T_W = 1024, T_N = 1280, T_DEC = 1792, TABSZ = 2048;
constexpr int DN0 = TAB0 + 2 * TABSZ, SSQ0 = DN0 + 512, LDS_NEED = SSQ0 + 2048;
typedef short v4i16_t __attribute__((ext_vector_type(4)));
typedef float f32x16 __attribute__((ext_vector_type(16)));
typedef unsigned u32x2 __attribute__((ext_vector_type(2)));
typedef unsigned u32x4 __attribute__((ext_vector_type(4)));
__device__ __forceinline__ int OFF(int row, int ch) { return 256 * row + 16 * (ch ^ (((row & 3) << 2) | ((row >> 2) & 3))); }
__device__ __forceinline__ unsigned cvtpk(float lo, float hi) { unsigned r; asm volatile("v_cvt_pk_bf16_f32 %0, %1, %2" : "=v"(r) : "v"(lo), "v"(hi)); return r; }
__device__ __forceinline__ bf16x8 pack8r(const f32x16& x, int b0) { u32x4 w; w.x = cvtpk(x[b0], x[b0 + 1]); w.y = cvtpk(x[b0 + 2], x[b0 + 3]); w.z = cvtpk(x[b0 + 4], x[b0 + 5]); w.w = cvtpk(x[b0 + 6], x[b0 + 7]); return __builtin_bit_cast(bf16x8, w); }
__device__ __forceinline__ v4i16_t trr(LAS unsigned char* p) { return __builtin_amdgcn_ds_read_tr16_b64_v4i16((LAS v4i16_t*)p); }
__device__ __forceinline__ bf16x8 join8(v4i16_t a, v4i16_t b) { return (bf16x8){a[0], a[1], a[2], a[3], b[0], b[1], b[2], b[3]}; }

__device__ __forceinline__ void mlstm_unit(int b, int h, LAS unsigned char* lds, const bf16_t* __restrict__ H1, const float* __restrict__ GI, const float* __restrict__ GF, const float* __restrict__ normw, bf16_t* __restrict__ Y) {
    int tid_ = threadIdx.x; asm volatile("" : "+v"(tid_));
    const int tid = tid_, wid = __builtin_amdgcn_readfirstlane(tid >> 6), lane = tid & 63, r32 = lane & 31, hi = lane >> 5;
    const size_t row0 = (size_t)b * SEQ;
    constexpr int NC = SEQ / 64;
    const int lt = tid - 256;
    float m_carry = 0.f; float n_reg0 = 0.f, n_reg1 = 0.f;
#define MLS_TAB(p) (lds + TAB0 + (p) * TABSZ)
#define MLS_LOAD_TILES(cn) do { const int pn_ = (cn) & 1; u32x4 tv[16];                                                               \
        _Pragma("unroll") for (int x = 0; x < 4; ++x) _Pragma("unroll") for (int i = 0; i < 4; ++i) { const int idx = lt + 256 * i, row = idx >> 4, ch = idx & 15; \
            tv[x * 4 + i] = *(const u32x4*)(H1 + (row0 + (size_t)(cn) * 64 + row) * 2048 + x * 512 + h * 128 + 8 * ch); }                                        \
        _Pragma("unroll") for (int x = 0; x < 4; ++x) _Pragma("unroll") for (int i = 0; i < 4; ++i) { const int idx = lt + 256 * i, row = idx >> 4, ch = idx & 15; \
            *(LAS u32x4*)(lds + pn_ * 65536 + x * TILE + OFF(row, ch)) = tv[x * 4 + i]; } } while (0)
#define MLS_GATES(cn) do { const int pn_ = (cn) & 1; const size_t rw = row0 + (size_t)(cn) * 64 + lane;                                   \
        const float gi = GI[rw * 4 + h], gf = GF[rw * 4 + h];                                                                            \
        const float lf = fminf(gf, 0.f) - log1pf(__expf(-fabsf(gf)));                                                                     \
        float bb = lf;                                                                                                                    \
        _Pragma("unroll") for (int o = 1; o < 64; o <<= 1) { const float v_ = __shfl_up(bb, o); if (lane >= o) bb += v_; }               \
        const float aa = gi - bb; float mx = aa;                                                                                          \
        _Pragma("unroll") for (int o = 1; o < 64; o <<= 1) { const float v_ = __shfl_up(mx, o); if (lane >= o) mx = fmaxf(mx, v_); }      \
        const float Mv = fmaxf(mx, m_carry); const float M63 = __shfl(Mv, 63), b63 = __shfl(bb, 63);                                      \
        LAS float* tb_ = (LAS float*)MLS_TAB(pn_);                                                                                       \
        tb_[T_A / 4 + lane] = aa; tb_[T_M / 4 + lane] = Mv; tb_[T_SC / 4 + lane] = __expf(m_carry - Mv); tb_[T_EM / 4 + lane] = __expf(-(bb + Mv)); \
        tb_[T_W / 4 + lane] = __expf(aa - M63); if (lane == 0) tb_[T_DEC / 4] = __expf(m_carry - M63);                                    \
        m_carry = b63 + M63; } while (0)

    f32x16 X[4]; f32x16 hg[2]; float dint[2] = {0.f, 0.f}, sc_r[2] = {0.f, 0.f}, em_r[2] = {1.f, 1.f};
#pragma unroll
    for (int kb = 0; kb < 4; ++kb) X[kb] = f32x16{};
    hg[0] = f32x16{}; hg[1] = f32x16{};
    const int w = wid;
    const int g16 = (lane >> 4) & 1, q4 = (lane & 15) >> 2, p4 = lane & 3;
    if (wid >= 4) {
        MLS_LOAD_TILES(0);
        if (wid == 4) MLS_GATES(0);
        if (wid == 5) { LAS float* tb_ = (LAS float*)MLS_TAB(0); tb_[T_N / 4 + lane] = 0.f; tb_[T_N / 4 + 64 + lane] = 0.f; }
    }
    __syncthreads();
#pragma unroll 1
    for (int c = 0; c < NC; ++c) {
        const int p = c & 1;
        LAS unsigned char* Qt = lds + p * 65536; LAS unsigned char* Kt = Qt + TILE; LAS unsigned char* Vt = Qt + 2 * TILE; LAS unsigned char* Ot = Qt + 3 * TILE;
        LAS float* tab = (LAS float*)MLS_TAB(p);
        if (wid < 4) {
            if (c > 0) { const int pp = p ^ 1;
#pragma unroll
                for (int tb = 0; tb < 2; ++tb) { const int t = 32 * tb + r32;
                    const float den = dint[tb] + sc_r[tb] * ((LAS float*)(lds + DN0))[pp * 64 + t]; const float inv = 1.f / fmaxf(fabsf(den), em_r[tb]);
                    LAS float* sq = (LAS float*)(lds + SSQ0) + pp * 256 + t; const float ssq = ((sq[0] + sq[64]) + (sq[128] + sq[192])) * inv * inv;
                    const float scale = inv * rsqrtf(ssq * (1.f / 128.f) + RMS_EPS);
                    bf16_t* dst = Y + (row0 + (size_t)(c - 1) * 64 + t) * 1024 + h * 128 + 32 * w + 4 * hi;
#pragma unroll
                    for (int q = 0; q < 4; ++q) { u32x2 o2; o2.x = cvtpk(hg[tb][4 * q] * scale, hg[tb][4 * q + 1] * scale); o2.y = cvtpk(hg[tb][4 * q + 2] * scale, hg[tb][4 * q + 3] * scale); *(u32x2*)(dst + 8 * q) = o2; } } }
            sc_r[0] = tab[T_SC / 4 + r32]; sc_r[1] = tab[T_SC / 4 + 32 + r32]; em_r[0] = tab[T_EM / 4 + r32]; em_r[1] = tab[T_EM / 4 + 32 + r32];
            f32x16 acc[2]; acc[0] = f32x16{}; acc[1] = f32x16{};
#pragma unroll
            for (int kb = 0; kb < 4; ++kb)
#pragma unroll
                for (int s2 = 0; s2 < 2; ++s2) { const bf16x8 a = pack8r(X[kb], 8 * s2);
#pragma unroll
                    for (int tb = 0; tb < 2; ++tb) { const int t = 32 * tb + r32;
                        const v4i16_t lo = *(const LAS v4i16_t*)(Qt + OFF(t, 4 * kb + 2 * s2) + 8 * hi), hi8 = *(const LAS v4i16_t*)(Qt + OFF(t, 4 * kb + 2 * s2 + 1) + 8 * hi);
                        acc[tb] = __builtin_amdgcn_mfma_f32_32x32x16_bf16(a, join8(lo, hi8), acc[tb], 0, 0, 0); } }
#pragma unroll
            for (int tb = 0; tb < 2; ++tb)
#pragma unroll
                for (int r = 0; r < 16; ++r) acc[tb][r] *= sc_r[tb];
            float dsum[2] = {0.f, 0.f};
#pragma unroll
            for (int tl = 0; tl < 3; ++tl) { const int sb = tl >> 1, tb = (tl + 1) >> 1;
                f32x16 st = f32x16{};
#pragma unroll
                for (int ks = 0; ks < 8; ++ks) { const bf16x8 a = *(const LAS bf16x8*)(Kt + OFF(32 * sb + r32, 2 * ks + hi)), bq = *(const LAS bf16x8*)(Qt + OFF(32 * tb + r32, 2 * ks + hi));
                    st = __builtin_amdgcn_mfma_f32_32x32x16_bf16(a, bq, st, 0, 0, 0); }
                const float Mt = tab[T_M / 4 + 32 * tb + r32];
#pragma unroll
                for (int q = 0; q < 4; ++q) { const f32x4 a4 = *(const LAS f32x4*)(tab + T_A / 4 + 32 * sb + 8 * q + 4 * hi);
#pragma unroll
                    for (int i = 0; i < 4; ++i) { float e = __expf(a4[i] - Mt); if (sb == tb && (8 * q + 4 * hi + i) > r32) e = 0.f; const float v = st[4 * q + i] * e; st[4 * q + i] = v; dsum[tb] += v; } }
#pragma unroll
                for (int ks = 0; ks < 2; ++ks) { const int s0 = 32 * sb + 16 * ks + 4 * hi;
                    const v4i16_t lo = trr(Vt + OFF(s0 + q4, 4 * w + 2 * g16 + (p4 >> 1)) + 8 * (p4 & 1)), hi8 = trr(Vt + OFF(s0 + 8 + q4, 4 * w + 2 * g16 + (p4 >> 1)) + 8 * (p4 & 1));
                    acc[tb] = __builtin_amdgcn_mfma_f32_32x32x16_bf16(join8(lo, hi8), pack8r(st, 8 * ks), acc[tb], 0, 0, 0); } }
#pragma unroll
            for (int tb = 0; tb < 2; ++tb) { dsum[tb] += __shfl_xor(dsum[tb], 32); dint[tb] = dsum[tb]; }
#pragma unroll
            for (int tb = 0; tb < 2; ++tb) { const int t = 32 * tb + r32; float ss = 0.f;
#pragma unroll
                for (int r = 0; r < 16; ++r) ss += acc[tb][r] * acc[tb][r];
                ss += __shfl_xor(ss, 32);
                if (hi == 0) ((LAS float*)(lds + SSQ0))[p * 256 + w * 64 + t] = ss;
#pragma unroll
                for (int q = 0; q < 4; ++q) { const u32x2 ov = *(const LAS u32x2*)(Ot + OFF(t, 4 * w + q) + 8 * hi);
                    const float o0 = __builtin_bit_cast(float, ov.x << 16), o1 = __builtin_bit_cast(float, ov.x & 0xffff0000u), o2 = __builtin_bit_cast(float, ov.y << 16), o3 = __builtin_bit_cast(float, ov.y & 0xffff0000u);
                    const f32x4 nw4 = *(const f32x4*)(normw + h * 128 + 32 * w + 8 * q + 4 * hi);
                    hg[tb][4 * q] = acc[tb][4 * q] * sigmoidf_(o0) * nw4[0]; hg[tb][4 * q + 1] = acc[tb][4 * q + 1] * sigmoidf_(o1) * nw4[1];
                    hg[tb][4 * q + 2] = acc[tb][4 * q + 2] * sigmoidf_(o2) * nw4[2]; hg[tb][4 * q + 3] = acc[tb][4 * q + 3] * sigmoidf_(o3) * nw4[3]; } }
            const float dec = tab[T_DEC / 4];
#pragma unroll
            for (int kb = 0; kb < 4; ++kb)
#pragma unroll
                for (int r = 0; r < 16; ++r) X[kb][r] *= dec;
#pragma unroll
            for (int ks = 0; ks < 4; ++ks) { const int s0 = 16 * ks + 8 * hi;
                const v4i16_t vlo = trr(Vt + OFF(s0 + q4, 4 * w + 2 * g16 + (p4 >> 1)) + 8 * (p4 & 1)), vhi = trr(Vt + OFF(s0 + 4 + q4, 4 * w + 2 * g16 + (p4 >> 1)) + 8 * (p4 & 1));
                const f32x4 w0 = *(const LAS f32x4*)(tab + T_W / 4 + s0), w1 = *(const LAS f32x4*)(tab + T_W / 4 + s0 + 4);
                u32x4 bwv;
                bwv.x = cvtpk(bf2f((bf16_t)vlo[0]) * w0[0], bf2f((bf16_t)vlo[1]) * w0[1]); bwv.y = cvtpk(bf2f((bf16_t)vlo[2]) * w0[2], bf2f((bf16_t)vlo[3]) * w0[3]);
                bwv.z = cvtpk(bf2f((bf16_t)vhi[0]) * w1[0], bf2f((bf16_t)vhi[1]) * w1[1]); bwv.w = cvtpk(bf2f((bf16_t)vhi[2]) * w1[2], bf2f((bf16_t)vhi[3]) * w1[3]);
                const bf16x8 bw = __builtin_bit_cast(bf16x8, bwv);
#pragma unroll
                for (int kb = 0; kb < 4; ++kb) {
                    const v4i16_t klo = trr(Kt + OFF(s0 + q4, 4 * kb + 2 * g16 + (p4 >> 1)) + 8 * (p4 & 1)), khi = trr(Kt + OFF(s0 + 4 + q4, 4 * kb + 2 * g16 + (p4 >> 1)) + 8 * (p4 & 1));
                    X[kb] = __builtin_amdgcn_mfma_f32_32x32x16_bf16(join8(klo, khi), bw, X[kb], 0, 0, 0); } }
        } else {
            if (c + 1 < NC) MLS_LOAD_TILES(c + 1);
            if (wid == 4) { if (c + 1 < NC) MLS_GATES(c + 1); }
            else if (wid == 5) {
                const float dec = tab[T_DEC / 4]; float a0 = 0.f, a1 = 0.f;
                for (int s = 0; s < 64; ++s) { const float ws_ = tab[T_W / 4 + s];
                    a0 += ws_ * bf2f(*(const LAS bf16_t*)(Kt + OFF(s, lane >> 3) + 2 * (lane & 7))); a1 += ws_ * bf2f(*(const LAS bf16_t*)(Kt + OFF(s, 8 + (lane >> 3)) + 2 * (lane & 7))); }
                n_reg0 = dec * n_reg0 + a0; n_reg1 = dec * n_reg1 + a1;
                LAS float* tn = (LAS float*)MLS_TAB(p ^ 1); tn[T_N / 4 + lane] = n_reg0; tn[T_N / 4 + 64 + lane] = n_reg1;
            } else if (wid == 6) {
                float d = 0.f;
#pragma unroll
                for (int ch = 0; ch < 16; ++ch) { const u32x4 qv = *(const LAS u32x4*)(Qt + OFF(lane, ch)); const f32x4 n0 = *(const LAS f32x4*)(tab + T_N / 4 + 8 * ch), n1 = *(const LAS f32x4*)(tab + T_N / 4 + 8 * ch + 4);
                    d += __builtin_bit_cast(float, qv.x << 16) * n0[0] + __builtin_bit_cast(float, qv.x & 0xffff0000u) * n0[1] + __builtin_bit_cast(float, qv.y << 16) * n0[2] + __builtin_bit_cast(float, qv.y & 0xffff0000u) * n0[3]
                       + __builtin_bit_cast(float, qv.z << 16) * n1[0] + __builtin_bit_cast(float, qv.z & 0xffff0000u) * n1[1] + __builtin_bit_cast(float, qv.w << 16) * n1[2] + __builtin_bit_cast(float, qv.w & 0xffff0000u) * n1[3]; }
                ((LAS float*)(lds + DN0))[p * 64 + lane] = d;
            }
        }
        __syncthreads();
    }
    if (wid < 4) {
        const int pp = (NC - 1) & 1;
#pragma unroll
        for (int tb = 0; tb < 2; ++tb) { const int t = 32 * tb + r32;
            const float den = dint[tb] + sc_r[tb] * ((LAS float*)(lds + DN0))[pp * 64 + t]; const float inv = 1.f / fmaxf(fabsf(den), em_r[tb]);
            LAS float* sq = (LAS float*)(lds + SSQ0) + pp * 256 + t; const float ssq = ((sq[0] + sq[64]) + (sq[128] + sq[192])) * inv * inv;
            const float scale = inv * rsqrtf(ssq * (1.f / 128.f) + RMS_EPS);
            bf16_t* dst = Y + (row0 + (size_t)(NC - 1) * 64 + t) * 1024 + h * 128 + 32 * w + 4 * hi;
#pragma unroll
            for (int q = 0; q < 4; ++q) { u32x2 o2; o2.x = cvtpk(hg[tb][4 * q] * scale, hg[tb][4 * q + 1] * scale); o2.y = cvtpk(hg[tb][4 * q + 2] * scale, hg[tb][4 * q + 3] * scale); *(u32x2*)(dst + 8 * q) = o2; } }
    }
    __syncthreads();
#undef MLS_TAB
#undef MLS_LOAD_TILES
#undef MLS_GATES
}
}
__global__ void __launch_bounds__(512, 2) k_mlstm_fast(const bf16_t* H1, const float* GI, const float* GF, const float* normw, bf16_t* Y) {
    extern __shared__ __attribute__((aligned(16))) unsigned char lds_ml[];
    mls::mlstm_unit((int)blockIdx.x >> 2, (int)blockIdx.x & 3, (LAS unsigned char*)lds_ml, H1, GI, GF, normw, Y);
}
template <class Epi> static void sgemm(const bf16_t* A, int lda, const bf16_t* Bt, int ldb, int M, int N, int K, Epi e, hipStream_t st) {
    k_sgemm<Epi><<<dim3((M / 128) * (N / 128)), dim3(256), 0, st>>>(A, Bt, e, lda, ldb, M, N, K, 0);
}
extern "C" void kernel_launch(void* const* d_in, const int* in_sizes, int n_in, void* d_out, int out_size, void* d_ws, size_t ws_size, hipStream_t stream) {
    if (n_in != 21 || in_sizes[0] != T * DM || out_size != T * DM || ws_size < WS_END) { fprintf(stderr, "kernel_launch: unexpected shapes (n_in %d, in0 %d, out %d, ws %zu)\n", n_in, n_in > 0 ? in_sizes[0] : -1, out_size, ws_size); return; }
    static bool attr_done = false;
    if (!attr_done) { attr_done = true;
        hipError_t e = hipFuncSetAttribute((const void*)mk_fwd<false>, hipFuncAttributeMaxDynamicSharedMemorySize, MK_LDS);
        if (e != hipSuccess) fprintf(stderr, "kernel_launch: hipFuncSetAttribute: %s\n", hipGetErrorString(e));
        e = hipFuncSetAttribute((const void*)k_mlstm_fast, hipFuncAttributeMaxDynamicSharedMemorySize, mls::LDS_NEED);
        if (e != hipSuccess) fprintf(stderr, "kernel_launch: hipFuncSetAttribute(mlstm): %s\n", hipGetErrorString(e));
        e = hipFuncSetAttribute((const void*)k_attn_fast, hipFuncAttributeMaxDynamicSharedMemorySize, att::LDS_BYTES);
        if (e != hipSuccess) fprintf(stderr, "kernel_launch: hipFuncSetAttribute(attn): %s\n", hipGetErrorString(e)); }
    const float* x = (const float*)d_in[0];
    const float *mnorm = (const float*)d_in[5], *lscale = (const float*)d_in[12];
    const float *conv_w = (const float*)d_in[14], *conv_b = (const float*)d_in[15];
    const float *ln_mix_g = (const float*)d_in[17], *ln_mix_b = (const float*)d_in[18], *ln_ffn_g = (const float*)d_in[19], *ln_ffn_b = (const float*)d_in[20];
    float* out = (float*)d_out; unsigned char* ws = (unsigned char*)d_ws;
    const WsPtrs P = ws_ptrs(ws);
    auto nblk = [](size_t n, int b) { return dim3((unsigned)((n + b - 1) / b)); };
    Args a{}; for (int i = 0; i < 21; ++i) a.in[i] = d_in[i]; a.out = out; a.ws = ws;
    for (int ph = 0; ph < 3; ++ph) { a.ph_lo = ph; a.ph_hi = ph + 1; mk_fwd<false><<<dim3(256), dim3(MK_THREADS), MK_LDS, stream>>>(a); }
    k_attn_fast<<<dim3(256), dim3(512), att::LDS_BYTES, stream>>>(P.QA, P.KVB, P.KR, P.Y);
    k_mlstm_fast<<<dim3(NB * 4), dim3(512), mls::LDS_NEED, stream>>>(P.H1, P.GI, P.GF, mnorm, P.Y);
    for (int ph = 3; ph < 17; ++ph) { a.ph_lo = ph; a.ph_hi = ph + 1; mk_fwd<false><<<dim3(256), dim3(MK_THREADS), MK_LDS, stream>>>(a); }
}
```

Baseline: 2.771 ms.

## Fuse all phases into one cooperative persistent kernel with grid barriers

Replaces the sequence of per-phase launches and separate attention/mLSTM kernels with a single cooperative launch. Phases are separated by a grid sync and a custom per-XCD barrier, and the attention and mLSTM work is folded into an in-kernel mixer phase. Dead prep and naive kernels are removed. The aim is to cut launch overhead and inter-kernel gaps, at the cost of grid-wide barrier overhead and possible load imbalance, since the grid is limited to one block per CU.

```diff
diff --git a/kernel.hip b/kernel.hip
--- a/kernel.hip
+++ b/kernel.hip
@@ -35,48 +35,6 @@
 __device__ __forceinline__ float sigmoidf_(float x) { return 1.f / (1.f + __expf(-x)); }
 
 __host__ __device__ __forceinline__ int rope_dim_of_slot(int p) { const int g = p >> 3, i = p & 7; return (i < 4) ? (4 * g + i) : (32 + 4 * g + (i - 4)); }
-
-__global__ void k_prep_win(const float* __restrict__ w, bf16_t* __restrict__ dst) {
-    const size_t idx = (size_t)blockIdx.x * blockDim.x + threadIdx.x; if (idx >= (size_t)NIN * DM) return;
-    const int n = (int)(idx / DM), k = (int)(idx % DM);
-    int oc = -1; float sc = 1.f;
-    if (n < 2048) { oc = n; if (n >= 512 && n < 1024) sc = 0.08838834764831845f; }
-    else if (n < 2304) oc = 2056 + (n - 2048);
-    else if (n < 2432) oc = 2312 + (n - 2304);
-    else if (n < 2496) oc = 2440 + rope_dim_of_slot(n - 2432);
-    else if (n < 2500) oc = 2048 + (n - 2496);
-    else if (n < 2504) oc = 2052 + (n - 2500);
-    const float v = (oc >= 0) ? w[(size_t)k * IN_COLS + oc] * sc : 0.f;
-    dst[idx] = (bf16_t)f2bf(v);
-}
-__global__ void k_prep_wuq(const float* __restrict__ w, const float* __restrict__ g, bf16_t* __restrict__ dst) {
-    const int idx = blockIdx.x * blockDim.x + threadIdx.x; if (idx >= 768 * 256) return;
-    const int n = idx / 256, k = idx % 256, h = n / 192, d = n % 192;
-    const int oc = h * 192 + (d < 128 ? d : 128 + rope_dim_of_slot(d - 128));
-    dst[idx] = (bf16_t)f2bf(w[(size_t)k * 768 + oc] * g[k]);
-}
-__global__ void k_prep_wukv(const float* __restrict__ w, const float* __restrict__ g, bf16_t* __restrict__ dst) {
-    const int idx = blockIdx.x * blockDim.x + threadIdx.x; if (idx >= 1024 * 128) return;
-    const int n = idx / 128, k = idx % 128;
-    dst[idx] = (bf16_t)f2bf(w[(size_t)k * 1024 + n] * g[k]);
-}
-__global__ void k_prep_tr(const float* __restrict__ w, bf16_t* __restrict__ dst, int K, int N) {
-    const size_t idx = (size_t)blockIdx.x * blockDim.x + threadIdx.x; if (idx >= (size_t)K * N) return;
-    const int n = (int)(idx / K), k = (int)(idx % K);
-    dst[idx] = (bf16_t)f2bf(w[(size_t)k * N + n]);
-}
-__global__ void k_prep_wup(const float* __restrict__ w, bf16_t* __restrict__ dst) {
-    const size_t idx = (size_t)blockIdx.x * blockDim.x + threadIdx.x; if (idx >= (size_t)FF2 * DM) return;
-    const int p = (int)(idx / DM), k = (int)(idx % DM);
-    const int pn = p >> 8, r = p & 255, oc = ((r >> 7) ? FF : 0) + 128 * pn + (r & 127);
-    dst[idx] = (bf16_t)f2bf(w[(size_t)k * FF2 + oc]);
-}
-__global__ void k_prep_x(const float* __restrict__ x, bf16_t* __restrict__ xb) {
-    const size_t idx = (size_t)blockIdx.x * blockDim.x + threadIdx.x; if (idx >= (size_t)T * DM / 4) return;
-    const f32x4 v = ((const f32x4*)x)[idx];
-    uint2 o; o.x = f2bf(v[0]) | (f2bf(v[1]) << 16); o.y = f2bf(v[2]) | (f2bf(v[3]) << 16);
-    ((uint2*)xb)[idx] = o;
-}
 __device__ __forceinline__ void sincos_reduced(double r, double& s, double& c) {
     const double r2 = r * r;
     double ss = 1.0, cc = 1.0;
@@ -86,176 +44,6 @@
     for (int n = 26; n >= 2; n -= 2) cc = 1.0 - cc * r2 / (double)((n) * (n - 1));
     s = r * ss; c = cc;
 }
-__global__ void k_prep_rope(const int* __restrict__ pos, float* __restrict__ cs, float* __restrict__ sn) {
-    const int idx = blockIdx.x * blockDim.x + threadIdx.x; if (idx >= T * 32) return;
-    const int t = idx >> 5, r = idx & 31;
-    const float inv_freq = (float)pow(10000.0, -(double)r / 32.0);
-    const float ang = (float)pos[t] * inv_freq;
-    const double a = (double)ang;
-    const double n = rint(a * 0.15915494309189535);
-    double rr = fma(-n, 6.283185307179586, a); rr = fma(-n, 2.4492935982947064e-16, rr);
-    double s, c; sincos_reduced(rr, s, c);
-    cs[idx] = (float)c; sn[idx] = (float)s;
-}
-
-template <class Epi>
-__global__ __launch_bounds__(256) void k_sgemm(const bf16_t* __restrict__ A, const bf16_t* __restrict__ Bt, Epi epi, int lda, int ldb, int M, int N, int K, int pad_) {
-    const int wid = threadIdx.x >> 6, lane = threadIdx.x & 63, fr = lane & 15, fq = lane >> 4;
-    const int nbn = N / 128, bm = blockIdx.x / nbn, bn = blockIdx.x % nbn;
-    const int r0 = bm * 128 + (wid >> 1) * 64, c0 = bn * 128 + (wid & 1) * 64;
-    f32x4 acc[4][4];
-#pragma unroll
-    for (int i = 0; i < 4; ++i)
-#pragma unroll
-        for (int j = 0; j < 4; ++j) acc[i][j] = (f32x4){0.f, 0.f, 0.f, 0.f};
-    const bf16_t* ap = A + (size_t)(r0 + fr) * lda + fq * 8;
-    const bf16_t* bp = Bt + (size_t)(c0 + fr) * ldb + fq * 8;
-    for (int k0 = 0; k0 < K; k0 += 32) {
-        bf16x8 a[4], b[4];
-#pragma unroll
-        for (int i = 0; i < 4; ++i) { a[i] = *(const bf16x8*)(ap + (size_t)(16 * i) * lda + k0); b[i] = *(const bf16x8*)(bp + (size_t)(16 * i) * ldb + k0); }
-#pragma unroll
-        for (int mi = 0; mi < 4; ++mi)
-#pragma unroll
-            for (int ni = 0; ni < 4; ++ni) acc[mi][ni] = __builtin_amdgcn_mfma_f32_16x16x32_bf16(a[mi], b[ni], acc[mi][ni], 0, 0, 0);
-    }
-#pragma unroll
-    for (int mi = 0; mi < 4; ++mi)
-#pragma unroll
-        for (int ni = 0; ni < 4; ++ni)
-#pragma unroll
-            for (int j = 0; j < 4; ++j) epi(r0 + 16 * mi + 4 * fq + j, c0 + 16 * ni + fr, acc[mi][ni][j]);
-}
-struct EpiWin { bf16_t* H1; float* Hs; __device__ void operator()(int r, int c, float v) const { if (c < 2048) H1[(size_t)r * 2048 + c] = (bf16_t)f2bf(v); else Hs[(size_t)r * 512 + (c - 2048)] = v; } };
-struct EpiRs { bf16_t* O; const float* ssq; int ldo; int which; float inv_n; int pad; __device__ void operator()(int r, int c, float v) const {
-    const float* s = ssq + (size_t)r * 8 + which * 4; const float rs = rsqrtf(((s[0] + s[1]) + (s[2] + s[3])) * inv_n + RMS_EPS); O[(size_t)r * ldo + c] = (bf16_t)f2bf(v * rs); } };
-struct EpiF32 { float* O; const float* cscale; int ldo; int coff; __device__ void operator()(int r, int c, float v) const { O[(size_t)r * ldo + coff + c] = cscale ? v * cscale[coff + c] : v; } };
-struct EpiB16 { bf16_t* O; int ldo; int pad; __device__ void operator()(int r, int c, float v) const { O[(size_t)r * ldo + c] = (bf16_t)f2bf(v); } };
-
-__global__ __launch_bounds__(256) void k_rowpass(const float* __restrict__ Hs, const float* __restrict__ cs, const float* __restrict__ sn, const float* __restrict__ b_i, const float* __restrict__ b_f,
-                                               bf16_t* __restrict__ CQ, bf16_t* __restrict__ CKV, bf16_t* __restrict__ KR, float* __restrict__ SSQ, float* __restrict__ GI, float* __restrict__ GF) {
-    const int row = blockIdx.x * 4 + (threadIdx.x >> 6), lane = threadIdx.x & 63; if (row >= T) return;
-    const float* h = Hs + (size_t)row * 512;
-    const f32x4 q = *(const f32x4*)(h + lane * 4);
-    float sq = (q[0] * q[0] + q[1] * q[1]) + (q[2] * q[2] + q[3] * q[3]); sq = wave_sum(sq);
-    { uint2 o; o.x = f2bf(q[0]) | (f2bf(q[1]) << 16); o.y = f2bf(q[2]) | (f2bf(q[3]) << 16); *(uint2*)(CQ + (size_t)row * 256 + lane * 4) = o; }
-    float sk = 0.f;
-    if (lane < 32) { const f32x4 kv = *(const f32x4*)(h + 256 + lane * 4); sk = (kv[0] * kv[0] + kv[1] * kv[1]) + (kv[2] * kv[2] + kv[3] * kv[3]);
-        uint2 o; o.x = f2bf(kv[0]) | (f2bf(kv[1]) << 16); o.y = f2bf(kv[2]) | (f2bf(kv[3]) << 16); *(uint2*)(CKV + (size_t)row * 128 + lane * 4) = o; }
-    sk = wave_sum(sk);
-    if (lane < 8) SSQ[(size_t)row * 8 + lane] = (lane == 0) ? sq : (lane == 4 ? sk : 0.f);
-    if (lane < 32) { const int r = lane, g = r >> 2, i = r & 3; const float x1 = h[384 + 8 * g + i], x2 = h[384 + 8 * g + 4 + i], c = cs[(size_t)row * 32 + r], s = sn[(size_t)row * 32 + r];
-        KR[(size_t)row * 64 + 8 * g + i] = (bf16_t)f2bf(x1 * c - x2 * s); KR[(size_t)row * 64 + 8 * g + 4 + i] = (bf16_t)f2bf(x2 * c + x1 * s); }
-    if (lane < 4) { GI[(size_t)row * 4 + lane] = h[448 + lane] + b_i[lane]; GF[(size_t)row * 4 + lane] = h[452 + lane] + b_f[lane]; }
-}
-__global__ void k_rope_q(bf16_t* __restrict__ QA, const float* __restrict__ cs, const float* __restrict__ sn) {
-    const int idx = blockIdx.x * blockDim.x + threadIdx.x; if (idx >= T * 4 * 32) return;
-    const int row = idx >> 7, h = (idx >> 5) & 3, r = idx & 31, g = r >> 2, i = r & 3;
-    bf16_t* p = QA + (size_t)row * 768 + h * 192 + 128 + 8 * g + i;
-    const float x1 = bf2f(p[0]), x2 = bf2f(p[4]), c = cs[(size_t)row * 32 + r], s = sn[(size_t)row * 32 + r];
-    p[0] = (bf16_t)f2bf(x1 * c - x2 * s); p[4] = (bf16_t)f2bf(x2 * c + x1 * s);
-}
-
-__global__ __launch_bounds__(256) void k_attn_naive(const bf16_t* __restrict__ QA, const bf16_t* __restrict__ KVB, const bf16_t* __restrict__ KR, bf16_t* __restrict__ Y) {
-    __shared__ unsigned Kt[64][97];
-    __shared__ unsigned Vt[64][65];
-    const int qblk = blockIdx.x % (SEQ / 64), bh = blockIdx.x / (SEQ / 64), b = bh >> 2, h = bh & 3;
-    const int tid = threadIdx.x, qi = tid >> 2, part = tid & 3;
-    const int qpos = qblk * 64 + qi; const size_t qrow = (size_t)b * SEQ + qpos;
-    float q[48];
-#pragma unroll
-    for (int i = 0; i < 48; ++i) q[i] = bf2f(QA[qrow * 768 + h * 192 + part * 48 + i]);
-    float o[32];
-#pragma unroll
-    for (int i = 0; i < 32; ++i) o[i] = 0.f;
-    float m = -1e30f, l = 0.f;
-    const float scale = 0.07216878364870322f;
-    for (int kt = 0; kt <= qblk; ++kt) {
-        __syncthreads();
-        for (int e = tid; e < 64 * 96; e += 256) { const int j = e / 96, c = e % 96; const size_t krow = (size_t)b * SEQ + kt * 64 + j;
-            unsigned v; if (c < 64) v = *(const unsigned*)(KVB + krow * 1024 + h * 256 + 2 * c); else v = *(const unsigned*)(KR + krow * 64 + 2 * (c - 64)); Kt[j][c] = v; }
-        for (int e = tid; e < 64 * 64; e += 256) { const int j = e / 64, c = e % 64; const size_t krow = (size_t)b * SEQ + kt * 64 + j; Vt[j][c] = *(const unsigned*)(KVB + krow * 1024 + h * 256 + 128 + 2 * c); }
-        __syncthreads();
-        for (int j = 0; j < 64; ++j) {
-            float s = 0.f;
-#pragma unroll
-            for (int i = 0; i < 24; ++i) { const unsigned w = Kt[j][part * 24 + i]; s += q[2 * i] * __builtin_bit_cast(float, w << 16) + q[2 * i + 1] * __builtin_bit_cast(float, w & 0xffff0000u); }
-            s += __shfl_xor(s, 1); s += __shfl_xor(s, 2);
-            s *= scale;
-            if (kt * 64 + j > qpos) s = -__builtin_inff();
-            const float mn = fmaxf(m, s), al = __expf(m - mn), p = __expf(s - mn);
-            l = l * al + p; m = mn;
-#pragma unroll
-            for (int i = 0; i < 16; ++i) { const unsigned w = Vt[j][part * 16 + i]; o[2 * i] = o[2 * i] * al + p * __builtin_bit_cast(float, w << 16); o[2 * i + 1] = o[2 * i + 1] * al + p * __builtin_bit_cast(float, w & 0xffff0000u); }
-        }
-    }
-    const float il = 1.f / l;
-#pragma unroll
-    for (int i = 0; i < 32; ++i) Y[qrow * 1024 + 512 + h * 128 + part * 32 + i] = (bf16_t)f2bf(o[i] * il);
-}
-
-__global__ __launch_bounds__(256) void k_mlstm_naive(const bf16_t* __restrict__ H1, const float* __restrict__ GI, const float* __restrict__ GF, const float* __restrict__ nw, bf16_t* __restrict__ Y) {
-    __shared__ float qs[128], ks[128], vs[128], red[8];
-    const int b = blockIdx.x >> 2, h = blockIdx.x & 3, tid = threadIdx.x, v = tid >> 1, kh = tid & 1, wid = tid >> 6, lane = tid & 63;
-    float C[64];
-#pragma unroll
-    for (int i = 0; i < 64; ++i) C[i] = 0.f;
-    float n = 0.f;
-    const float gw = nw[h * 128 + v];
-    for (int s = 0; s < SEQ; ++s) {
-        const size_t row = (size_t)b * SEQ + s;
-        if (tid < 128) { qs[tid] = bf2f(H1[row * 2048 + h * 128 + tid]); ks[tid] = bf2f(H1[row * 2048 + 512 + h * 128 + tid]); vs[tid] = bf2f(H1[row * 2048 + 1024 + h * 128 + tid]); }
-        const float ig = __expf(GI[row * 4 + h]), fg = sigmoidf_(GF[row * 4 + h]);
-        __syncthreads();
-        const float vv = vs[v] * ig; float acc = 0.f;
-#pragma unroll
-        for (int i = 0; i < 64; ++i) { C[i] = fg * C[i] + vv * ks[64 * kh + i]; acc += C[i] * qs[64 * kh + i]; }
-        acc += __shfl_xor(acc, 1);
-        float dp = 0.f;
-        if (tid < 128) { n = fg * n + ig * ks[tid]; dp = n * qs[tid]; }
-        dp = wave_sum(dp);
-        if (lane == 0) red[wid] = dp;
-        __syncthreads();
-        const float den = red[0] + red[1];
-        const float hv = acc / fmaxf(fabsf(den), 1.f);
-        float sq = (kh == 0) ? hv * hv : 0.f; sq = wave_sum(sq);
-        if (lane == 0) red[4 + wid] = sq;
-        __syncthreads();
-        const float rs = rsqrtf(((red[4] + red[5]) + (red[6] + red[7])) * (1.f / 128.f) + RMS_EPS);
-        if (kh == 0) { const float og = sigmoidf_(bf2f(H1[row * 2048 + 1536 + h * 128 + v])); Y[row * 1024 + h * 128 + v] = (bf16_t)f2bf(hv * rs * gw * og); }
-    }
-}
-
-__global__ __launch_bounds__(256) void k_ln(const float* xin, const float* __restrict__ ys, const float* __restrict__ g, const float* __restrict__ bta, float* out, bf16_t* __restrict__ outb) {
-    const int row = blockIdx.x * 4 + (threadIdx.x >> 6), lane = threadIdx.x & 63; if (row >= T) return;
-    f32x4 v[4]; float s = 0.f;
-#pragma unroll
-    for (int j = 0; j < 4; ++j) { const f32x4 a = *(const f32x4*)(xin + (size_t)row * DM + j * 256 + lane * 4), y = *(const f32x4*)(ys + (size_t)row * DM + j * 256 + lane * 4); v[j] = a * ALPHA + y; s += (v[j][0] + v[j][1]) + (v[j][2] + v[j][3]); }
-    const float mean = wave_sum(s) * (1.f / DM); float s2 = 0.f;
-#pragma unroll
-    for (int j = 0; j < 4; ++j) { v[j] = v[j] - mean; s2 += (v[j][0] * v[j][0] + v[j][1] * v[j][1]) + (v[j][2] * v[j][2] + v[j][3] * v[j][3]); }
-    const float rstd = rsqrtf(wave_sum(s2) * (1.f / DM) + LN_EPS);
-#pragma unroll
-    for (int j = 0; j < 4; ++j) { const int c = j * 256 + lane * 4; const f32x4 gg = *(const f32x4*)(g + c), bb = *(const f32x4*)(bta + c); const f32x4 o = v[j] * rstd * gg + bb;
-        *(f32x4*)(out + (size_t)row * DM + c) = o; uint2 w; w.x = f2bf(o[0]) | (f2bf(o[1]) << 16); w.y = f2bf(o[2]) | (f2bf(o[3]) << 16); *(uint2*)(outb + (size_t)row * DM + c) = w; }
-}
-
-__global__ void k_convact(const bf16_t* __restrict__ U, const float* __restrict__ cw, const float* __restrict__ cb, bf16_t* __restrict__ G, int row0, int pad_) {
-    const size_t idx = (size_t)blockIdx.x * blockDim.x + threadIdx.x; if (idx >= (size_t)(T / 2) * FF) return;
-    const int rl = (int)(idx / FF), c = (int)(idx % FF), row = row0 + rl, s = row % SEQ;
-    const int pg = 256 * (c >> 7) + (c & 127), pv = pg + 128;
-    float gate = cb[c], val = cb[FF + c];
-#pragma unroll
-    for (int j = 0; j < 3; ++j) { const int d = 2 - j; if (s - d >= 0) { gate += cw[j * FF2 + c] * bf2f(U[(size_t)(rl - d) * FF2 + pg]); val += cw[j * FF2 + FF + c] * bf2f(U[(size_t)(rl - d) * FF2 + pv]); } }
-    G[(size_t)row * FF + c] = (bf16_t)f2bf(gate * sigmoidf_(gate) * val);
-}
-__global__ void k_pool(const float* __restrict__ X, bf16_t* __restrict__ PB) {
-    const size_t idx = (size_t)blockIdx.x * blockDim.x + threadIdx.x; if (idx >= (size_t)T * DM) return;
-    const int row = (int)(idx / DM), ch = (int)(idx % DM), s = row % SEQ, w = 2 << (ch >> 8), cnt = (s + 1 < w) ? s + 1 : w;
-    float sum = 0.f; for (int j = 0; j < cnt; ++j) sum += X[(size_t)(row - j) * DM + ch];
-    PB[idx] = (bf16_t)f2bf(sum / (float)cnt - X[idx]);
-}
-
 namespace pg8 {
 #define PG8_LAS __attribute__((address_space(3)))
 typedef unsigned u32x4 __attribute__((ext_vector_type(4)));
@@ -286,8 +74,8 @@
 __device__ __forceinline__ u32x4 pack8(const f32x4& a, const f32x4& b) { u32x4 w; w.x = cvt_pk_bf16(a[0], a[1]); w.y = cvt_pk_bf16(a[2], a[3]); w.z = cvt_pk_bf16(b[0], b[1]); w.w = cvt_pk_bf16(b[2], b[3]); return w; }
 
 template <class Epi, class Sched, class AMap, bool ALIGN_EPI, bool SP2>
-__device__ __forceinline__ void gemm_phase(PG8_LAS unsigned char* lds, const Gemm g, const Sched& S, const Epi& E) {
-    int tid_ = threadIdx.x; asm volatile("" : "+v"(tid_));
+__device__ __forceinline__ void gemm_phase(PG8_LAS unsigned char* lds, const Gemm g, const Sched& S, const Epi& E, int tid_in) {
+    int tid_ = tid_in; asm volatile("" : "+v"(tid_));
     const int tid = tid_, wid = __builtin_amdgcn_readfirstlane(tid >> 6), lane = tid & 63, wr = wid >> 2, wc = wid & 3, fr = lane & 15, fq = lane >> 4;
     const int K = g.K, nt = K / BK;
     unsigned voffA[2], voffB[2];
@@ -543,7 +331,7 @@
 
 #define LAS __attribute__((address_space(3)))
 typedef unsigned v4u __attribute__((ext_vector_type(4)));
-constexpr int MK_THREADS = 512, MK_LDS = 131072 + 4096;
+constexpr int MK_THREADS = 512, MK_LDS = 139264, MK_QWORD = 139248;
 struct Args { const void* in[21]; float* out; unsigned char* ws; int ph_lo, ph_hi; };
 __device__ __forceinline__ unsigned pk2(float lo, float hi) { return f2bf(lo) | (f2bf(hi) << 16); }
 
@@ -573,8 +361,8 @@
     p.KR = (bf16_t*)(ws + WS_KR); p.CKV = (bf16_t*)(ws + WS_CKV); p.CQ = (bf16_t*)(ws + WS_CQ); p.XNB = (bf16_t*)(ws + WS_XNB); p.H1 = (bf16_t*)(ws + WS_H1); p.KVB = (bf16_t*)(ws + WS_KVB); p.QA = (bf16_t*)(ws + WS_QA); p.Y = (bf16_t*)(ws + WS_Y);
     p.COS = (float*)(ws + WS_COS); p.SIN = (float*)(ws + WS_SIN); p.GI = (float*)(ws + WS_GI); p.GF = (float*)(ws + WS_GF); p.SSQ = (float*)(ws + WS_SSQ); return p; }
 
-__device__ __forceinline__ void p0_prologue(const Args& a, const WsPtrs& P, LAS unsigned char* lds) {
-    int tid_ = threadIdx.x; asm volatile("" : "+v"(tid_));
+__device__ __forceinline__ void p0_prologue(const Args& a, const WsPtrs& P, LAS unsigned char* lds, int tid_in) {
+    int tid_ = tid_in; asm volatile("" : "+v"(tid_));
     const int tid = tid_, lane = tid & 63, wave = __builtin_amdgcn_readfirstlane(tid >> 6);
     LAS float* scr = (LAS float*)(lds + wave * 16384);
     const int gw = blockIdx.x * 8 + wave, NGW = gridDim.x * 8;
@@ -603,8 +391,8 @@
 }
 
 
-__device__ __forceinline__ void ln_phase(const float* xin, const float* __restrict__ ys, const float* __restrict__ g, const float* __restrict__ bta, float* out, bf16_t* __restrict__ outb) {
-    int tid_ = threadIdx.x; asm volatile("" : "+v"(tid_));
+__device__ __forceinline__ void ln_phase(const float* xin, const float* __restrict__ ys, const float* __restrict__ g, const float* __restrict__ bta, float* out, bf16_t* __restrict__ outb, int tid_in) {
+    int tid_ = tid_in; asm volatile("" : "+v"(tid_));
     const int lane = tid_ & 63, gw = blockIdx.x * 8 + (tid_ >> 6), NGW = gridDim.x * 8;
     f32x4 gg[4], bb[4];
 #pragma unroll
@@ -622,8 +410,8 @@
             *(f32x4*)(out + (size_t)row * DM + c) = o; uint2 w; w.x = pk2(o[0], o[1]); w.y = pk2(o[2], o[3]); *(uint2*)(outb + (size_t)row * DM + c) = w; }
     }
 }
-__device__ __forceinline__ void pool_phase(const float* __restrict__ X, bf16_t* __restrict__ PB) {
-    int tid_ = threadIdx.x; asm volatile("" : "+v"(tid_));
+__device__ __forceinline__ void pool_phase(const float* __restrict__ X, bf16_t* __restrict__ PB, int tid_in) {
+    int tid_ = tid_in; asm volatile("" : "+v"(tid_));
     const size_t gt = (size_t)blockIdx.x * MK_THREADS + tid_, NGT = (size_t)gridDim.x * MK_THREADS;
     for (size_t i = gt; i < (size_t)T * DM / 4; i += NGT) {
         const int row = (int)(i >> 8), c4 = (int)(i & 255), s = row & (SEQ - 1), w = 2 << (c4 >> 6), cnt = (s + 1 < w) ? s + 1 : w;
@@ -634,57 +422,6 @@
     }
 }
 
-template <bool COOP>
-__global__ void __launch_bounds__(MK_THREADS, 2) mk_fwd(Args a) {
-    extern __shared__ __attribute__((aligned(16))) unsigned char lds_raw[];
-    LAS unsigned char* lds = (LAS unsigned char*)lds_raw;
-    const WsPtrs P = ws_ptrs(a.ws);
-    const int lo = a.ph_lo, hi = a.ph_hi, G = gridDim.x;
-#define IN(k) (lo <= (k) && (k) < hi)
-    if (IN(0)) { p0_prologue(a, P, lds); __syncthreads(); }
-    if (IN(1)) {
-        pg8::Gemm g{P.XNB, P.Win_t, DM, DM, DM, 0}; pg8::StaticOrder S; S.init(T / 256, NIN / 256, G, (int)blockIdx.x);
-        pg8::EpiWin E{P.H1, P.CQ, P.CKV, P.KR, P.SSQ, P.GI, P.GF, P.COS, P.SIN, (const float*)a.in[3], (const float*)a.in[4]};
-        pg8::gemm_phase<pg8::EpiWin, pg8::StaticOrder, pg8::AMapStd, true, true>(lds, g, S, E);
-    }
-    if (IN(2)) {
-        { pg8::Gemm g{P.CQ, P.Wuq_t, 256, 256, 256, 0}; pg8::StaticOrder S; S.init(T / 256, 3, G, (int)blockIdx.x);
-          pg8::EpiUq E{P.QA, P.SSQ, P.COS, P.SIN};
-          pg8::gemm_phase<pg8::EpiUq, pg8::StaticOrder, pg8::AMapStd, true, true>(lds, g, S, E); }
-        { pg8::Gemm g{P.CKV, P.Wukv_t, 128, 128, 128, 0}; pg8::StaticOrder S; S.init(T / 256, 4, G, (int)blockIdx.x);
-          pg8::EpiUkv E{P.KVB, P.SSQ};
-          pg8::gemm_phase<pg8::EpiUkv, pg8::StaticOrder, pg8::AMapStd, true, true>(lds, g, S, E); }
-    }
-    if (IN(3)) {
-        pg8::Gemm g{P.Y, P.Wout_t, DM, DM, DM, 0}; pg8::StaticOrder S; S.init(T / 256, 4, G, (int)blockIdx.x);
-        pg8::EpiF32 E{(float*)(a.ws + WS_YS_A), nullptr, DM, 0};
-        pg8::gemm_phase<pg8::EpiF32, pg8::StaticOrder, pg8::AMapStd, true, true>(lds, g, S, E);
-    }
-    if (IN(4)) ln_phase((const float*)a.in[0], (const float*)(a.ws + WS_YS_A), (const float*)a.in[17], (const float*)a.in[18], a.out, P.XNB);
-#pragma unroll 1
-    for (int l = 0; l < 2; ++l) {
-        const int pb = 5 + 6 * l;
-        if (l == 1) {
-            if (IN(8)) pool_phase(a.out, (bf16_t*)(a.ws + WS_PB));
-            if (IN(9)) { pg8::Gemm g{(const bf16_t*)(a.ws + WS_PB), P.Wpool_t, 256, DM, 256, 512}; pg8::StaticOrder S; S.init(T / 256, 4, G, (int)blockIdx.x);
-                pg8::EpiF32 E{(float*)(a.ws + WS_YS_C), (const float*)a.in[12], DM, 0};
-                pg8::gemm_phase<pg8::EpiF32, pg8::StaticOrder, pg8::AMapStd, true, true>(lds, g, S, E); }
-            if (IN(10)) ln_phase(a.out, (const float*)(a.ws + WS_YS_C), (const float*)a.in[17] + DM, (const float*)a.in[18] + DM, a.out, P.XNB);
-        }
-        if (IN(pb)) {
-            pg8::Gemm g{P.XNB, P.Wup_t + (size_t)l * FF2 * DM, DM, DM, DM, 0}; pg8::StaticOrder S; S.init(131, 22, G, (int)blockIdx.x);
-            pg8::EpiConv E{(bf16_t*)(a.ws + WS_G), (const float*)a.in[14] + (size_t)l * 3 * FF2, (const float*)a.in[15] + (size_t)l * FF2};
-            pg8::gemm_phase<pg8::EpiConv, pg8::StaticOrder, pg8::AMapConv, true, true>(lds, g, S, E);
-        }
-        if (IN(pb + 1)) {
-            pg8::Gemm g{(const bf16_t*)(a.ws + WS_G), P.Wdn_t + (size_t)l * DM * FF, FF, FF, FF, 0}; pg8::StaticOrder S; S.init(T / 256, 4, G, (int)blockIdx.x);
-            pg8::EpiF32 E{(float*)(a.ws + WS_YS_B), nullptr, DM, 0};
-            pg8::gemm_phase<pg8::EpiF32, pg8::StaticOrder, pg8::AMapStd, true, true>(lds, g, S, E);
-        }
-        if (IN(pb + 2)) ln_phase(a.out, (const float*)(a.ws + WS_YS_B), (const float*)a.in[19] + (size_t)l * DM, (const float*)a.in[20] + (size_t)l * DM, a.out, P.XNB);
-    }
-#undef IN
-}
 namespace att {
 constexpr int DK = 192, DV = 128, NW = 8, QBLK = 32, KVBLK = 64, QB = NW * QBLK;
 constexpr int LQ = 768, LKN = 1024, LKR = 64, LV = 1024, LO = 1024;
@@ -777,8 +514,8 @@
                              st_k2 = load8((R_).Kr + (size_t)((k0) + rr_) * LKR + 8 * cr_); } while (0)
 #define SWRITE_H(bf) do { *(bf16x8*)(V_lds + (bf) * SHM_V + vst0) = st_v0; *(bf16x8*)(V_lds + (bf) * SHM_V + vst1) = st_v1; \
                           *(bf16x8*)(K_lds + (bf) * SHM_K + kws) = st_k0; *(bf16x8*)(K_lds + (bf) * SHM_K + kws + 32 * 384) = st_k1; *(bf16x8*)(K_lds + (bf) * SHM_K + kwr) = st_k2; } while (0)
-__device__ __forceinline__ void attn_block(const BlockRef& cur, char* lds) {
-    int tid_ = threadIdx.x; asm volatile("" : "+v"(tid_));
+__device__ __forceinline__ void attn_block(const BlockRef& cur, char* lds, int tid_in) {
+    int tid_ = tid_in; asm volatile("" : "+v"(tid_));
     const int tid = tid_, wid = __builtin_amdgcn_readfirstlane(tid >> 6), lane = tid & 63, r32 = lane & 31, hi = lane >> 5;
     const int NT = (cur.P0 + QB - 1) / KVBLK + 1;
     const int qlo = cur.P0 + wid * QBLK, qm = qlo + r32 - 4 * hi;
@@ -826,16 +563,6 @@
     r.Q = QA + (row0 + (size_t)qb * QB) * LQ + h * DK; r.Kn = KVB + row0 * LKN + h * 256; r.Kr = KR + row0 * LKR; r.V = KVB + row0 * LV + h * 256 + 128;
     r.O = Y + (row0 + (size_t)qb * QB) * LO + 512 + h * DV; r.P0 = qb * QB; return r;
 }
-__device__ __forceinline__ void attn_phase(char* lds, const bf16_t* QA, const bf16_t* KVB, const bf16_t* KR, bf16_t* Y, int first_item, int item_stride, int n_items) {
-    for (int L = first_item; L < n_items; L += item_stride) {
-        attn_block(block_ref(L >> 3, L & 7, QA, KVB, KR, Y), lds);
-        attn_block(block_ref(L >> 3, 15 - (L & 7), QA, KVB, KR, Y), lds);
-    }
-}
-}
-__global__ void __launch_bounds__(512, 2) k_attn_fast(const bf16_t* QA, const bf16_t* KVB, const bf16_t* KR, bf16_t* Y) {
-    extern __shared__ __attribute__((aligned(16))) char lds_attn[];
-    att::attn_phase(lds_attn, QA, KVB, KR, Y, (int)blockIdx.x, (int)gridDim.x, 256);
 }
 namespace mls {
 constexpr int TILE = 16384, TAB0 = 131072;
@@ -851,8 +578,8 @@
 __device__ __forceinline__ v4i16_t trr(LAS unsigned char* p) { return __builtin_amdgcn_ds_read_tr16_b64_v4i16((LAS v4i16_t*)p); }
 __device__ __forceinline__ bf16x8 join8(v4i16_t a, v4i16_t b) { return (bf16x8){a[0], a[1], a[2], a[3], b[0], b[1], b[2], b[3]}; }
 
-__device__ __forceinline__ void mlstm_unit(int b, int h, LAS unsigned char* lds, const bf16_t* __restrict__ H1, const float* __restrict__ GI, const float* __restrict__ GF, const float* __restrict__ normw, bf16_t* __restrict__ Y) {
-    int tid_ = threadIdx.x; asm volatile("" : "+v"(tid_));
+__device__ __forceinline__ void mlstm_unit(int b, int h, LAS unsigned char* lds, const bf16_t* __restrict__ H1, const float* __restrict__ GI, const float* __restrict__ GF, const float* __restrict__ normw, bf16_t* __restrict__ Y, int tid_in) {
+    int tid_ = tid_in; asm volatile("" : "+v"(tid_));
     const int tid = tid_, wid = __builtin_amdgcn_readfirstlane(tid >> 6), lane = tid & 63, r32 = lane & 31, hi = lane >> 5;
     const size_t row0 = (size_t)b * SEQ;
     constexpr int NC = SEQ / 64;
@@ -904,6 +631,7 @@
                     bf16_t* dst = Y + (row0 + (size_t)(c - 1) * 64 + t) * 1024 + h * 128 + 32 * w + 4 * hi;
 #pragma unroll
                     for (int q = 0; q < 4; ++q) { u32x2 o2; o2.x = cvtpk(hg[tb][4 * q] * scale, hg[tb][4 * q + 1] * scale); o2.y = cvtpk(hg[tb][4 * q + 2] * scale, hg[tb][4 * q + 3] * scale); *(u32x2*)(dst + 8 * q) = o2; } } }
+            __builtin_amdgcn_sched_barrier(0);
             sc_r[0] = tab[T_SC / 4 + r32]; sc_r[1] = tab[T_SC / 4 + 32 + r32]; em_r[0] = tab[T_EM / 4 + r32]; em_r[1] = tab[T_EM / 4 + 32 + r32];
             f32x16 acc[2]; acc[0] = f32x16{}; acc[1] = f32x16{};
 #pragma unroll
@@ -918,6 +646,7 @@
             for (int tb = 0; tb < 2; ++tb)
 #pragma unroll
                 for (int r = 0; r < 16; ++r) acc[tb][r] *= sc_r[tb];
+            __builtin_amdgcn_sched_barrier(0);
             float dsum[2] = {0.f, 0.f};
 #pragma unroll
             for (int tl = 0; tl < 3; ++tl) { const int sb = tl >> 1, tb = (tl + 1) >> 1;
@@ -936,6 +665,7 @@
                     acc[tb] = __builtin_amdgcn_mfma_f32_32x32x16_bf16(join8(lo, hi8), pack8r(st, 8 * ks), acc[tb], 0, 0, 0); } }
 #pragma unroll
             for (int tb = 0; tb < 2; ++tb) { dsum[tb] += __shfl_xor(dsum[tb], 32); dint[tb] = dsum[tb]; }
+            __builtin_amdgcn_sched_barrier(0);
 #pragma unroll
             for (int tb = 0; tb < 2; ++tb) { const int t = 32 * tb + r32; float ss = 0.f;
 #pragma unroll
@@ -948,6 +678,7 @@
                     const f32x4 nw4 = *(const f32x4*)(normw + h * 128 + 32 * w + 8 * q + 4 * hi);
                     hg[tb][4 * q] = acc[tb][4 * q] * sigmoidf_(o0) * nw4[0]; hg[tb][4 * q + 1] = acc[tb][4 * q + 1] * sigmoidf_(o1) * nw4[1];
                     hg[tb][4 * q + 2] = acc[tb][4 * q + 2] * sigmoidf_(o2) * nw4[2]; hg[tb][4 * q + 3] = acc[tb][4 * q + 3] * sigmoidf_(o3) * nw4[3]; } }
+            __builtin_amdgcn_sched_barrier(0);
             const float dec = tab[T_DEC / 4];
 #pragma unroll
             for (int kb = 0; kb < 4; ++kb)
@@ -1002,33 +733,187 @@
 #undef MLS_GATES
 }
 }
-__global__ void __launch_bounds__(512, 2) k_mlstm_fast(const bf16_t* H1, const float* GI, const float* GF, const float* normw, bf16_t* Y) {
-    extern __shared__ __attribute__((aligned(16))) unsigned char lds_ml[];
-    mls::mlstm_unit((int)blockIdx.x >> 2, (int)blockIdx.x & 3, (LAS unsigned char*)lds_ml, H1, GI, GF, normw, Y);
-}
-template <class Epi> static void sgemm(const bf16_t* A, int lda, const bf16_t* Bt, int ldb, int M, int N, int K, Epi e, hipStream_t st) {
-    k_sgemm<Epi><<<dim3((M / 128) * (N / 128)), dim3(256), 0, st>>>(A, Bt, e, lda, ldb, M, N, K, 0);
-}
+#include <hip/hip_cooperative_groups.h>
+namespace cg = cooperative_groups;
+__device__ __forceinline__ int lane_id_fresh() { int l; asm volatile("v_mbcnt_lo_u32_b32 %0, -1, 0\n\tv_mbcnt_hi_u32_b32 %0, -1, %0" : "=v"(l)); return l; }
+__device__ __forceinline__ void mixer_phase(LAS unsigned char* lds, unsigned char* lds_generic, unsigned* qctr, const WsPtrs& P, const float* normw, int wave_s) {
+    for (;;) {
+        const int tid = wave_s * 64 + lane_id_fresh();
+        if (tid == 0) *(volatile LAS unsigned*)(lds + MK_QWORD) = atomicAdd(qctr, 1u);
+        __syncthreads();
+        const unsigned it = *(volatile LAS unsigned*)(lds + MK_QWORD);
+        __syncthreads();
+        if (it >= 32u + 512u) break;
+        if (it < 32u) mls::mlstm_unit((int)(it >> 2), (int)(it & 3), lds, P.H1, P.GI, P.GF, normw, P.Y, tid);
+        else { const int j = (int)it - 32, qb = 15 - (j >> 5), bh = j & 31; att::attn_block(att::block_ref(bh, qb, P.QA, P.KVB, P.KR, P.Y), (char*)lds_generic, tid); }
+    }
+}
+
+#define XB_TMO      128
+#define XB_XCNT(j)  (256  + 64 * (j))
+#define XB_XSUB(j)  (1280 + 64 * (j))
+#define XB_XGEN(j)  (2304 + 64 * (j))
+#define XB_TOP      3328
+#define XB_TOPGEN   3392
+#define XCD_BAR_WORDS 3456
+#define XB_SPIN_CAP (1u << 20)
+__device__ __forceinline__ unsigned xb_ld(unsigned* p)              { return __hip_atomic_load(p, __ATOMIC_RELAXED, __HIP_MEMORY_SCOPE_AGENT); }
+__device__ __forceinline__ unsigned xb_add(unsigned* p, unsigned v) { return __hip_atomic_fetch_add(p, v, __ATOMIC_RELAXED, __HIP_MEMORY_SCOPE_AGENT); }
+__device__ __forceinline__ unsigned xb_xcc_id() { return (unsigned)__builtin_amdgcn_s_getreg((3 << 11) | 20) & 0xFu; }
+#define XB_SPIN(cond, bar) do { unsigned _sp = 0; while (cond) { __builtin_amdgcn_s_sleep(1); \
+    if ((++_sp & 255u) == 0u) { if (xb_ld(&(bar)[XB_TMO])) break; if (_sp > XB_SPIN_CAP) { atomicAdd(&(bar)[XB_TMO], 1u); break; } } } } while (0)
+__device__ __forceinline__ void xcd_barrier_complete(unsigned* bar, unsigned x, unsigned& nloc, unsigned& nx) {
+    const unsigned G = gridDim.x * gridDim.y * gridDim.z;
+    unsigned sum, cnt, mine, sp = 0u;
+    for (;;) {
+        sum = 0u; cnt = 0u; mine = 0u;
+#pragma unroll
+        for (unsigned j = 0; j < 16; ++j) { const unsigned c = xb_ld(&bar[XB_XCNT(j)]); sum += c; cnt += (c > 0u) ? 1u : 0u; mine = (j == x) ? c : mine; }
+        if (sum == G) break;
+        __builtin_amdgcn_s_sleep(1);
+        if ((++sp & 255u) == 0u) { if (xb_ld(&bar[XB_TMO])) break; if (sp > XB_SPIN_CAP) { atomicAdd(&bar[XB_TMO], 1u); break; } }
+    }
+    nloc = mine > 0u ? mine : 1u; nx = cnt > 0u ? cnt : 1u;
+}
+__device__ __forceinline__ void xcd_barrier(unsigned* bar, volatile LAS unsigned* st, bool leader) {
+    asm volatile("s_waitcnt vmcnt(0)" ::: "memory");
+    __syncthreads();
+    if (leader) {
+        const unsigned x = xb_xcc_id();
+        __builtin_amdgcn_s_waitcnt(0);
+        unsigned nloc = st[0], nx = st[1];
+        if (nloc == 0u) { xcd_barrier_complete(bar, x, nloc, nx); st[0] = nloc; st[1] = nx; }
+        const unsigned old = xb_add(&bar[XB_XSUB(x)], 1u);
+        const unsigned gen = old / nloc;
+        if (old + 1u == (gen + 1u) * nloc) {
+            __builtin_amdgcn_fence(__ATOMIC_RELEASE, "agent");
+            asm volatile("s_waitcnt vmcnt(0)" ::: "memory");
+            const unsigned og = xb_add(&bar[XB_TOP], 1u);
+            const unsigned tg = og / nx;
+            if (og + 1u == (tg + 1u) * nx) xb_add(&bar[XB_TOPGEN], 1u);
+            else XB_SPIN(xb_ld(&bar[XB_TOPGEN]) == tg, bar);
+            __builtin_amdgcn_fence(__ATOMIC_ACQUIRE, "agent");
+            xb_add(&bar[XB_XGEN(x)], 1u);
+            asm volatile("s_waitcnt vmcnt(0)" ::: "memory");
+        } else {
+            XB_SPIN(xb_ld(&bar[XB_XGEN(x)]) == gen, bar);
+            __builtin_amdgcn_fence(__ATOMIC_ACQUIRE, "agent");
+            asm volatile("s_waitcnt vmcnt(0)" ::: "memory");
+        }
+    }
+    __syncthreads();
+}
+constexpr int CW_BAR = 4096;
+typedef __attribute__((address_space(4))) const Args* KArgs;
+__device__ __forceinline__ Args kargs() {
+#if defined(__HIP_DEVICE_COMPILE__)
+    KArgs p = (KArgs)__builtin_amdgcn_kernarg_segment_ptr(); asm volatile("" : "+s"(p)); Args r; __builtin_memcpy(&r, p, sizeof(Args)); return r;
+#else
+    return Args{};
+#endif
+}
+template <bool COOP>
+__global__ void __launch_bounds__(MK_THREADS, 2) mk_fwd(Args a_unused) {
+    extern __shared__ __attribute__((aligned(16))) unsigned char lds_raw[];
+    LAS unsigned char* lds = (LAS unsigned char*)lds_raw;
+    int lo, hi; { const Args a0 = kargs(); lo = a0.ph_lo; hi = a0.ph_hi; }
+    const int G = gridDim.x;
+    const int wave_s = __builtin_amdgcn_readfirstlane((int)threadIdx.x >> 6);
+#define MK_TID() (wave_s * 64 + lane_id_fresh())
+#define PH_ARGS const Args a = kargs(); const WsPtrs P = ws_ptrs(a.ws); (void)P
+#define IN(k) (lo <= (k) && (k) < hi)
+#define SYNC(k) do { if constexpr (COOP) { if (IN(k) && IN((k) + 1)) { \
+        if ((k) == 0) { cg::this_grid().sync();     \
+            const Args a_ = kargs(); if (MK_TID() == 0) (void)xb_add((unsigned*)(a_.ws + WS_CTL) + CW_BAR + XB_XCNT(xb_xcc_id()), 1u); } \
+        else { const Args a_ = kargs(); xcd_barrier((unsigned*)(a_.ws + WS_CTL) + CW_BAR, (volatile LAS unsigned*)(lds + MK_QWORD + 8), MK_TID() == 0); } } } } while (0)
+    { const int t0 = MK_TID(); if (t0 < 4) ((LAS unsigned*)(lds + MK_QWORD))[t0] = 0u; }
+    __syncthreads();
+    if (IN(0)) { PH_ARGS; if (blockIdx.x == 0) { const int t0 = MK_TID(); unsigned* ctl = (unsigned*)(a.ws + WS_CTL); if (t0 == 0) ctl[0] = 0u; for (int i = t0; i < XCD_BAR_WORDS; i += MK_THREADS) ctl[CW_BAR + i] = 0u; }
+        p0_prologue(a, P, lds, MK_TID()); __syncthreads(); }
+    SYNC(0);
+    if (IN(1)) { PH_ARGS;
+        pg8::Gemm g{P.XNB, P.Win_t, DM, DM, DM, 0}; pg8::StaticOrder S; S.init(T / 256, NIN / 256, G, (int)blockIdx.x);
+        pg8::EpiWin E{P.H1, P.CQ, P.CKV, P.KR, P.SSQ, P.GI, P.GF, P.COS, P.SIN, (const float*)a.in[3], (const float*)a.in[4]};
+        pg8::gemm_phase<pg8::EpiWin, pg8::StaticOrder, pg8::AMapStd, true, true>(lds, g, S, E, MK_TID());
+    }
+    SYNC(1);
+    if (IN(2)) { PH_ARGS;
+        { pg8::Gemm g{P.CQ, P.Wuq_t, 256, 256, 256, 0}; pg8::StaticOrder S; S.init(T / 256, 3, G, (int)blockIdx.x);
+          pg8::EpiUq E{P.QA, P.SSQ, P.COS, P.SIN};
+          pg8::gemm_phase<pg8::EpiUq, pg8::StaticOrder, pg8::AMapStd, true, true>(lds, g, S, E, MK_TID()); }
+        { pg8::Gemm g{P.CKV, P.Wukv_t, 128, 128, 128, 0}; pg8::StaticOrder S; S.init(T / 256, 4, G, (int)blockIdx.x);
+          pg8::EpiUkv E{P.KVB, P.SSQ};
+          pg8::gemm_phase<pg8::EpiUkv, pg8::StaticOrder, pg8::AMapStd, true, true>(lds, g, S, E, MK_TID()); }
+    }
+    SYNC(2);
+    if (IN(3)) { PH_ARGS; mixer_phase(lds, lds_raw, (unsigned*)(a.ws + WS_CTL), P, (const float*)a.in[5], wave_s); }
+    SYNC(3);
+    if (IN(4)) { PH_ARGS;
+        pg8::Gemm g{P.Y, P.Wout_t, DM, DM, DM, 0}; pg8::StaticOrder S; S.init(T / 256, 4, G, (int)blockIdx.x);
+        pg8::EpiF32 E{(float*)(a.ws + WS_YS_A), nullptr, DM, 0};
+        pg8::gemm_phase<pg8::EpiF32, pg8::StaticOrder, pg8::AMapStd, true, true>(lds, g, S, E, MK_TID());
+    }
+    SYNC(4);
+    if (IN(5)) { PH_ARGS; ln_phase((const float*)a.in[0], (const float*)(a.ws + WS_YS_A), (const float*)a.in[17], (const float*)a.in[18], a.out, P.XNB, MK_TID()); }
+    SYNC(5);
+#pragma unroll 1
+    for (int l = 0; l < 2; ++l) {
+        const int pb = 6 + 6 * l;
+        if (l == 1) {
+            if (IN(9)) { PH_ARGS; pool_phase(a.out, (bf16_t*)(a.ws + WS_PB), MK_TID()); }
+            SYNC(9);
+            if (IN(10)) { PH_ARGS; pg8::Gemm g{(const bf16_t*)(a.ws + WS_PB), P.Wpool_t, 256, DM, 256, 512}; pg8::StaticOrder S; S.init(T / 256, 4, G, (int)blockIdx.x);
+                pg8::EpiF32 E{(float*)(a.ws + WS_YS_C), (const float*)a.in[12], DM, 0};
+                pg8::gemm_phase<pg8::EpiF32, pg8::StaticOrder, pg8::AMapStd, true, true>(lds, g, S, E, MK_TID()); }
+            SYNC(10);
+            if (IN(11)) { PH_ARGS; ln_phase(a.out, (const float*)(a.ws + WS_YS_C), (const float*)a.in[17] + DM, (const float*)a.in[18] + DM, a.out, P.XNB, MK_TID()); }
+            SYNC(11);
+        }
+        if (IN(pb)) { PH_ARGS;
+            pg8::Gemm g{P.XNB, P.Wup_t + (size_t)l * FF2 * DM, DM, DM, DM, 0}; pg8::StaticOrder S; S.init(131, 22, G, (int)blockIdx.x);
+            pg8::EpiConv E{(bf16_t*)(a.ws + WS_G), (const float*)a.in[14] + (size_t)l * 3 * FF2, (const float*)a.in[15] + (size_t)l * FF2};
+            pg8::gemm_phase<pg8::EpiConv, pg8::StaticOrder, pg8::AMapConv, true, true>(lds, g, S, E, MK_TID());
+        }
+        SYNC(pb);
+        if (IN(pb + 1)) { PH_ARGS;
+            pg8::Gemm g{(const bf16_t*)(a.ws + WS_G), P.Wdn_t + (size_t)l * DM * FF, FF, FF, FF, 0}; pg8::StaticOrder S; S.init(T / 256, 4, G, (int)blockIdx.x);
+            pg8::EpiF32 E{(float*)(a.ws + WS_YS_B), nullptr, DM, 0};
+            pg8::gemm_phase<pg8::EpiF32, pg8::StaticOrder, pg8::AMapStd, true, true>(lds, g, S, E, MK_TID());
+        }
+        SYNC(pb + 1);
+        if (IN(pb + 2)) { PH_ARGS; ln_phase(a.out, (const float*)(a.ws + WS_YS_B), (const float*)a.in[19] + (size_t)l * DM, (const float*)a.in[20] + (size_t)l * DM, a.out, P.XNB, MK_TID()); }
+        SYNC(pb + 2);
+    }
+#undef IN
+#undef SYNC
+#undef PH_ARGS
+#undef MK_TID
+}
+constexpr int N_PHASES = 18;
+
+#ifndef MK_ONE_LAUNCH
+#define MK_ONE_LAUNCH 1
+#endif
 extern "C" void kernel_launch(void* const* d_in, const int* in_sizes, int n_in, void* d_out, int out_size, void* d_ws, size_t ws_size, hipStream_t stream) {
     if (n_in != 21 || in_sizes[0] != T * DM || out_size != T * DM || ws_size < WS_END) { fprintf(stderr, "kernel_launch: unexpected shapes (n_in %d, in0 %d, out %d, ws %zu)\n", n_in, n_in > 0 ? in_sizes[0] : -1, out_size, ws_size); return; }
-    static bool attr_done = false;
-    if (!attr_done) { attr_done = true;
-        hipError_t e = hipFuncSetAttribute((const void*)mk_fwd<false>, hipFuncAttributeMaxDynamicSharedMemorySize, MK_LDS);
+    static int grid = 0;
+    if (grid == 0) {
+        int dev = 0, cus = 0, per_cu = 0;
+        (void)hipGetDevice(&dev); (void)hipDeviceGetAttribute(&cus, hipDeviceAttributeMultiprocessorCount, dev);
+        hipError_t e = hipFuncSetAttribute((const void*)mk_fwd<(MK_ONE_LAUNCH != 0)>, hipFuncAttributeMaxDynamicSharedMemorySize, MK_LDS);
         if (e != hipSuccess) fprintf(stderr, "kernel_launch: hipFuncSetAttribute: %s\n", hipGetErrorString(e));
-        e = hipFuncSetAttribute((const void*)k_mlstm_fast, hipFuncAttributeMaxDynamicSharedMemorySize, mls::LDS_NEED);
-        if (e != hipSuccess) fprintf(stderr, "kernel_launch: hipFuncSetAttribute(mlstm): %s\n", hipGetErrorString(e));
-        e = hipFuncSetAttribute((const void*)k_attn_fast, hipFuncAttributeMaxDynamicSharedMemorySize, att::LDS_BYTES);
-        if (e != hipSuccess) fprintf(stderr, "kernel_launch: hipFuncSetAttribute(attn): %s\n", hipGetErrorString(e)); }
-    const float* x = (const float*)d_in[0];
-    const float *mnorm = (const float*)d_in[5], *lscale = (const float*)d_in[12];
-    const float *conv_w = (const float*)d_in[14], *conv_b = (const float*)d_in[15];
-    const float *ln_mix_g = (const float*)d_in[17], *ln_mix_b = (const float*)d_in[18], *ln_ffn_g = (const float*)d_in[19], *ln_ffn_b = (const float*)d_in[20];
-    float* out = (float*)d_out; unsigned char* ws = (unsigned char*)d_ws;
-    const WsPtrs P = ws_ptrs(ws);
-    auto nblk = [](size_t n, int b) { return dim3((unsigned)((n + b - 1) / b)); };
-    Args a{}; for (int i = 0; i < 21; ++i) a.in[i] = d_in[i]; a.out = out; a.ws = ws;
-    for (int ph = 0; ph < 3; ++ph) { a.ph_lo = ph; a.ph_hi = ph + 1; mk_fwd<false><<<dim3(256), dim3(MK_THREADS), MK_LDS, stream>>>(a); }
-    k_attn_fast<<<dim3(256), dim3(512), att::LDS_BYTES, stream>>>(P.QA, P.KVB, P.KR, P.Y);
-    k_mlstm_fast<<<dim3(NB * 4), dim3(512), mls::LDS_NEED, stream>>>(P.H1, P.GI, P.GF, mnorm, P.Y);
-    for (int ph = 3; ph < 17; ++ph) { a.ph_lo = ph; a.ph_hi = ph + 1; mk_fwd<false><<<dim3(256), dim3(MK_THREADS), MK_LDS, stream>>>(a); }
-}
+        e = hipOccupancyMaxActiveBlocksPerMultiprocessor(&per_cu, (const void*)mk_fwd<(MK_ONE_LAUNCH != 0)>, MK_THREADS, MK_LDS);
+        if (e != hipSuccess || per_cu < 1) { fprintf(stderr, "kernel_launch: occupancy query: %s (%d per CU)\n", hipGetErrorString(e), per_cu); per_cu = 1; }
+        (void)hipGetLastError();
+        grid = (cus > 0 ? cus : 256) * 1;
+    }
+    Args a{}; for (int i = 0; i < 21; ++i) a.in[i] = d_in[i]; a.out = (float*)d_out; a.ws = (unsigned char*)d_ws;
+#if MK_ONE_LAUNCH
+    a.ph_lo = 0; a.ph_hi = 15;
+    void* args[] = {&a};
+    hipError_t e = hipLaunchCooperativeKernel((const void*)mk_fwd<true>, dim3(grid), dim3(MK_THREADS), args, MK_LDS, stream);
+    if (e != hipSuccess) fprintf(stderr, "kernel_launch: cooperative launch failed: %s (grid %d)\n", hipGetErrorString(e), grid);
+#else
+    for (int ph = 0; ph < 15; ++ph) { a.ph_lo = ph; a.ph_hi = ph + 1; mk_fwd<false><<<dim3(grid), dim3(MK_THREADS), MK_LDS, stream>>>(a); }
+#endif
+}
```

New measurement: 2.714 ms. 1.02x faster.
